# Kernel tuning notes

Measured on AMD Instinct MI355X. Metric: run time of the kernel, lower is better.

Reference implementation:

```python
"""Hybrid bidirectional encoder trunk: DEPTH interleaved layers, applied with the same weights to two request groups.

Layer l uses token mixer (l mod 2): even layers use dilated sliding-window attention (LongNet-style
mixture of dilations, denominator-weighted merge), odd layers use banded windowed grouped-query attention
with a learned per-head sink logit. Each mixer branch is widened Mamba-block style with a SiLU gate path.
Both use ALiBi. Every layer is adaLN-modulated by a per-sequence conditioning vector and post-normalised
with DeepNorm residual scaling: x <- LN(alpha*x + gate*mixer(x*(1+scale)+shift)).

Inputs : x_prompt (BATCH, SEQ, D_MODEL), x_sample (DEC_BATCH, DEC_SEQ, D_MODEL),
         c_prompt (BATCH, D_MODEL), c_sample (DEC_BATCH, D_MODEL), per-layer weights.
Outputs: (y_prompt (BATCH, SEQ, D_MODEL), y_sample (DEC_BATCH, DEC_SEQ, D_MODEL)).
"""
import jax, jax.numpy as jnp
from jax import lax
import numpy as np

D_MODEL = 1024
BATCH = 4
SEQ = 8192
DEPTH = 4
DEC_BATCH = 8
DEC_SEQ = 4096

N_MIXERS = 2
HEAD_DIM = 64
E_MIX = D_MODEL
A_GROUPS = ((128, 1), (512, 4), (2048, 16))
N_GROUPS_A = len(A_GROUPS)
H_A = E_MIX // HEAD_DIM
BLK_A = 64
QKV_A = 3 * N_GROUPS_A * E_MIX
IN_A = QKV_A + E_MIX
H_B = E_MIX // HEAD_DIM
KV_B = 4
REP_B = H_B // KV_B
WIN_B = 128
BLK_B = 128
DQ_B = H_B * HEAD_DIM
DKV_B = KV_B * HEAD_DIM
IN_B = DQ_B + 2 * DKV_B + E_MIX
N_LAYERS_A = (DEPTH + 1) // 2
N_LAYERS_B = DEPTH // 2
DEEPNORM_ALPHA = (2.0 * DEPTH) ** 0.25
DEEPNORM_BETA = (8.0 * DEPTH) ** -0.25
LN_EPS = 1e-5


def _alibi_slopes(n):
    return jnp.asarray(2.0 ** (-8.0 * np.arange(1, n + 1) / n), dtype=jnp.float32)


def _layernorm(h, g, b):
    h32 = h.astype(jnp.float32)
    mu = jnp.mean(h32, axis=-1, keepdims=True)
    var = jnp.mean(jnp.square(h32 - mu), axis=-1, keepdims=True)
    return ((h32 - mu) * lax.rsqrt(var + LN_EPS) * g.astype(jnp.float32) + b.astype(jnp.float32)).astype(h.dtype)


def _dilated_group(q, k, v, dil, n_side, slopes):
    """q,k,v: (B,S,H,Dh). Query t attends to t + dil*j, |j| <= n_side. Returns out (B,S,H,Dh) f32, lse (B,S,H)."""
    B, S, H, Dh = q.shape
    L = S // dil
    nb = -(-L // BLK_A)
    Lp = nb * BLK_A

    def to_res(t):
        t = t.reshape(B, L, dil, H, Dh).transpose(0, 2, 1, 3, 4)
        return jnp.pad(t, ((0, 0), (0, 0), (0, Lp - L), (0, 0), (0, 0)))

    def band(t):
        t = jnp.pad(t, ((0, 0), (0, 0), (BLK_A, BLK_A), (0, 0), (0, 0))).reshape(B, dil, nb + 2, BLK_A, H, Dh)
        return jnp.concatenate([t[:, :, :-2], t[:, :, 1:-1], t[:, :, 2:]], axis=3)

    qb = to_res(q).reshape(B, dil, nb, BLK_A, H, Dh)
    kb = band(to_res(k))
    vb = band(to_res(v))
    s = jnp.einsum('bgnqhd,bgnkhd->bgnhqk', qb, kb, preferred_element_type=jnp.float32) * (Dh ** -0.5)
    i = jnp.arange(BLK_A)[:, None]
    j = jnp.arange(3 * BLK_A)[None, :]
    rel = j - BLK_A - i
    kpos = jnp.arange(nb)[:, None, None] * BLK_A + (j - BLK_A)[None]
    valid = (jnp.abs(rel) <= n_side)[None] & (kpos >= 0) & (kpos < L)
    bias = -slopes[:, None, None] * (dil * jnp.abs(rel)).astype(jnp.float32)[None]
    s = jnp.where(valid[:, None], s + bias, -jnp.inf)
    m = jnp.max(s, axis=-1, keepdims=True)
    p = jnp.exp(s - m)
    den = jnp.sum(p, axis=-1, keepdims=True)
    o = jnp.einsum('bgnhqk,bgnkhd->bgnqhd', p / den, vb.astype(jnp.float32))
    lse = (m + jnp.log(den))[..., 0]
    o = o.reshape(B, dil, Lp, H, Dh)[:, :, :L].transpose(0, 2, 1, 3, 4).reshape(B, S, H, Dh)
    lse = lse.transpose(0, 1, 2, 4, 3).reshape(B, dil, Lp, H)[:, :, :L].transpose(0, 2, 1, 3).reshape(B, S, H)
    return o, lse


def _mixer_a(u, w_in, w_out):
    B, S, _ = u.shape
    proj = u @ w_in
    qkv = proj[..., :QKV_A].reshape(B, S, N_GROUPS_A, 3, H_A, HEAD_DIM)
    z = proj[..., QKV_A:]
    slopes = _alibi_slopes(H_A)
    outs, lses = [], []
    for g, (win, dil) in enumerate(A_GROUPS):
        o, l = _dilated_group(qkv[:, :, g, 0], qkv[:, :, g, 1], qkv[:, :, g, 2], dil, win // (2 * dil), slopes)
        outs.append(o)
        lses.append(l)
    wts = jax.nn.softmax(jnp.stack(lses), axis=0)[..., None]
    att = jnp.sum(wts * jnp.stack(outs), axis=0).reshape(B, S, E_MIX).astype(u.dtype)
    return (att * jax.nn.silu(z)) @ w_out


def _mixer_b(u, w_in, w_out, sink):
    B, S, _ = u.shape
    nb = S // BLK_B
    proj = u @ w_in
    q = proj[..., :DQ_B].reshape(B, nb, BLK_B, KV_B, REP_B, HEAD_DIM)
    k = proj[..., DQ_B:DQ_B + DKV_B].reshape(B, S, KV_B, HEAD_DIM)
    v = proj[..., DQ_B + DKV_B:DQ_B + 2 * DKV_B].reshape(B, S, KV_B, HEAD_DIM)
    z = proj[..., DQ_B + 2 * DKV_B:]

    def band(t):
        t = jnp.pad(t, ((0, 0), (BLK_B, BLK_B), (0, 0), (0, 0))).reshape(B, nb + 2, BLK_B, KV_B, HEAD_DIM)
        return jnp.concatenate([t[:, :-2], t[:, 1:-1], t[:, 2:]], axis=2)

    kb, vb = band(k), band(v)
    s = jnp.einsum('bnqgrd,bnkgd->bngrqk', q, kb, preferred_element_type=jnp.float32) * (HEAD_DIM ** -0.5)
    i = jnp.arange(BLK_B)[:, None]
    j = jnp.arange(3 * BLK_B)[None, :]
    rel = j - BLK_B - i
    kpos = jnp.arange(nb)[:, None, None] * BLK_B + (j - BLK_B)[None]
    valid = (jnp.abs(rel) <= WIN_B)[None] & (kpos >= 0) & (kpos < S)
    slopes = _alibi_slopes(H_B).reshape(KV_B, REP_B)
    bias = -slopes[:, :, None, None] * jnp.abs(rel).astype(jnp.float32)
    s = jnp.where(valid[:, None, None], s + bias, -jnp.inf)
    snk = sink.astype(jnp.float32).reshape(KV_B, REP_B)[:, :, None, None]
    m = jnp.maximum(jnp.max(s, axis=-1, keepdims=True), snk)
    p = jnp.exp(s - m)
    den = jnp.sum(p, axis=-1, keepdims=True) + jnp.exp(snk - m)
    o = jnp.einsum('bngrqk,bnkgd->bnqgrd', p / den, vb.astype(jnp.float32))
    o = o.reshape(B, S, E_MIX).astype(u.dtype)
    return (o * jax.nn.silu(z)) @ w_out


def _trunk(x, c, w_mod, b_mod, ln_g, ln_b, w_in_a, w_out_a, w_in_b, w_out_b, sink_b):
    for l in range(DEPTH):
        mod = jax.nn.silu(c) @ w_mod[l] + b_mod[l]
        shift, scale, gate = jnp.split(mod[:, None, :], 3, axis=-1)
        u = x * (1 + scale) + shift
        if l % N_MIXERS == 0:
            y = _mixer_a(u, w_in_a[l // N_MIXERS], w_out_a[l // N_MIXERS])
        else:
            y = _mixer_b(u, w_in_b[l // N_MIXERS], w_out_b[l // N_MIXERS], sink_b[l // N_MIXERS])
        x = _layernorm(DEEPNORM_ALPHA * x + gate * y, ln_g[l], ln_b[l])
    return x


def setup_inputs(seed: int = 0) -> dict:
    key = jax.random.key(seed)
    ks = jax.random.split(key, 15)
    f32 = jnp.float32
    d_sc = D_MODEL ** -0.5
    e_sc = E_MIX ** -0.5
    return {
        "x_prompt": jax.random.normal(ks[0], (BATCH, SEQ, D_MODEL), f32),
        "x_sample": jax.random.normal(ks[1], (DEC_BATCH, DEC_SEQ, D_MODEL), f32),
        "c_prompt": jax.random.normal(ks[2], (BATCH, D_MODEL), f32),
        "c_sample": jax.random.normal(ks[3], (DEC_BATCH, D_MODEL), f32),
        "w_mod": jax.random.normal(ks[4], (DEPTH, D_MODEL, 3 * D_MODEL), f32) * (0.5 * d_sc),
        "b_mod": jax.random.normal(ks[5], (DEPTH, 3 * D_MODEL), f32) * 0.01,
        "ln_g": 1.0 + 0.02 * jax.random.normal(ks[6], (DEPTH, D_MODEL), f32),
        "ln_b": 0.02 * jax.random.normal(ks[7], (DEPTH, D_MODEL), f32),
        "w_in_a": jax.random.normal(ks[8], (N_LAYERS_A, D_MODEL, IN_A), f32) * d_sc,
        "w_out_a": jax.random.normal(ks[9], (N_LAYERS_A, E_MIX, D_MODEL), f32) * (e_sc * DEEPNORM_BETA),
        "w_in_b": jax.random.normal(ks[10], (N_LAYERS_B, D_MODEL, IN_B), f32) * d_sc,
        "w_out_b": jax.random.normal(ks[11], (N_LAYERS_B, E_MIX, D_MODEL), f32) * (e_sc * DEEPNORM_BETA),
        "sink_b": jax.random.normal(ks[12], (N_LAYERS_B, H_B), f32),
    }


def reference(x_prompt, x_sample, c_prompt, c_sample, w_mod, b_mod, ln_g, ln_b,
              w_in_a, w_out_a, w_in_b, w_out_b, sink_b):
    y_prompt = _trunk(x_prompt, c_prompt, w_mod, b_mod, ln_g, ln_b, w_in_a, w_out_a, w_in_b, w_out_b, sink_b)
    y_sample = _trunk(x_sample, c_sample, w_mod, b_mod, ln_g, ln_b, w_in_a, w_out_a, w_in_b, w_out_b, sink_b)
    return (y_prompt, y_sample)
```

## Files before the change

kernel.hip:

```cpp
#include <hip/hip_runtime.h>
#include <hip/hip_cooperative_groups.h>
#include <cstdio>
#include <cstdint>
namespace cg = cooperative_groups;
namespace pg8 {
#define PG8_LAS __attribute__((address_space(3)))
typedef unsigned short bf16_t;
typedef short bf16x8 __attribute__((ext_vector_type(8)));
typedef float f32x4 __attribute__((ext_vector_type(4)));
typedef unsigned u32x4 __attribute__((ext_vector_type(4)));
constexpr int BM = 256, BK = 64, HALF = 128, HTB = HALF * BK * 2  , STAGE_BYTES = 8 * HTB, NXCD = 8, WGM = 8;

__host__ __device__ __forceinline__ int lds_byte(int r, int c) { const int st = (r >> 4) * 2 + (c >> 5), rr = r & 15, cc = c & 31, ob = rr * 64 + cc * 2; return st * 1024 + (ob ^ (((ob >> 9) & 1) << 5)); }
__host__ __device__ __forceinline__ void stage_rc(int b, int& R, int& C) { const int st = b / 1024, sb = b % 1024, swz = sb ^ (((sb >> 9) & 1) << 5); R = (st >> 1) * 16 + swz / 64; C = (st & 1) * 32 + (swz % 64) / 2; }
__host__ __device__ __forceinline__ int perm32(int rho) { const int n = rho >> 4, i = rho & 15; return 8 * (i >> 2) + 4 * n + (i & 3); }

struct Unit { int pm, pn; };
struct Gemm { const bf16_t* A; const bf16_t* Bt; int M, N, K; };

struct StaticOrder {
    int nM, nN, nwg, G, c;
    __host__ __device__ void init(int M, int N, int G_, int c_) { nM = M / BM; nN = N / BM; nwg = nM * nN; G = G_; c = c_; }
    __host__ __device__ bool next(int i, Unit& u) const {
        const long L = (long)i * G + c; if (L >= nwg) return false;
        int wgid = (int)L; { const int q = nwg / NXCD, r = nwg % NXCD, xcd = wgid % NXCD, off = wgid / NXCD; wgid = (xcd < r ? xcd * (q + 1) : r * (q + 1) + (xcd - r) * q) + off; }
        const int nig = WGM * nN, gid = wgid / nig, fm = gid * WGM, gsz = (nM - fm) < WGM ? (nM - fm) : WGM;
        u.pm = fm + ((wgid % nig) % gsz); u.pn = (wgid % nig) / gsz; return true;
    }
    __device__ __forceinline__ void a_ready(const Unit&) const {}
    __device__ __forceinline__ void done(const Unit&) const {}
};

__device__ __forceinline__ unsigned cvt_pk_bf16(float lo, float hi) { unsigned r; asm volatile("v_cvt_pk_bf16_f32 %0, %1, %2" : "=v"(r) : "v"(lo), "v"(hi)); return r; }
typedef float f32x2 __attribute__((ext_vector_type(2)));
__device__ __forceinline__ f32x2 gelu_pk(f32x2 v) {
    const f32x2 av = __builtin_elementwise_abs(v), d = av * 0.2316418882f + 1.0f;
    f32x2 t; t.x = __builtin_amdgcn_rcpf(d.x); t.y = __builtin_amdgcn_rcpf(d.y);
    f32x2 q = t * 0.5307027145f + (-0.7265760135f); q = q * t + 0.7107068705f; q = q * t + (-0.142248368f); q = q * t + 0.127414796f; q = q * t;
    const f32x2 s = (v * v) * (-0.72134752044f);
    f32x2 e; e.x = __builtin_amdgcn_exp2f(s.x); e.y = __builtin_amdgcn_exp2f(s.y);
    const f32x2 m = v * (q * e), r = v - m;
    f32x2 o; o.x = v.x < 0.f ? m.x : r.x; o.y = v.y < 0.f ? m.y : r.y; return o;
}

template <int ACT  > struct EpiBf16 {
    static constexpr bool PERM = true, AFTER_DRAIN = false; static_assert(ACT == 0 || ACT == 1, "EpiBf16: ACT is 0 (none) or 1 (gelu_pk)");
    bf16_t* O; int ldc; const float* bias; int split_cols; size_t split_stride; float scale0;
    __device__ __forceinline__ void operator()(const f32x4 (&acc)[2][2][4][2], const Unit& u, int wr, int wc, int fr, int fq) const {
        const int row0 = u.pm * BM + wr * 64 + fr; int colt = u.pn * BM; bf16_t* base = O;
        float sc = 1.f; if (split_cols) { const int t = colt / split_cols; base += (size_t)t * split_stride; colt -= t * split_cols; if (t == 0) sc = scale0; }
        const int col0 = colt + wc * 32 + 8 * fq, bcol0 = u.pn * BM + wc * 32 + 8 * fq;
        f32x4 bv[2][2];
#pragma unroll
        for (int bj = 0; bj < 2; ++bj)
#pragma unroll
            for (int n = 0; n < 2; ++n) bv[bj][n] = bias ? *(const f32x4*)(bias + bcol0 + bj * HALF + 4 * n) : (f32x4){0.f, 0.f, 0.f, 0.f};
#pragma unroll
        for (int ai = 0; ai < 2; ++ai)
#pragma unroll
            for (int m = 0; m < 4; ++m) { bf16_t* rowp = base + (size_t)(row0 + ai * HALF + m * 16) * ldc + col0;
#pragma unroll
                for (int bj = 0; bj < 2; ++bj) { f32x4 v0 = acc[ai][bj][m][0] + bv[bj][0], v1 = acc[ai][bj][m][1] + bv[bj][1];
                    if (ACT == 1) { f32x2 a = gelu_pk((f32x2){v0[0], v0[1]}), b = gelu_pk((f32x2){v0[2], v0[3]}), c = gelu_pk((f32x2){v1[0], v1[1]}), d = gelu_pk((f32x2){v1[2], v1[3]});
                        v0 = (f32x4){a.x, a.y, b.x, b.y}; v1 = (f32x4){c.x, c.y, d.x, d.y}; }
                    v0 = v0 * sc; v1 = v1 * sc; u32x4 w; w.x = cvt_pk_bf16(v0[0], v0[1]); w.y = cvt_pk_bf16(v0[2], v0[3]); w.z = cvt_pk_bf16(v1[0], v1[1]); w.w = cvt_pk_bf16(v1[2], v1[3]);
                    *(u32x4*)(rowp + bj * HALF) = w; } }
    }
};
struct EpiRes {
    static constexpr bool PERM = false, AFTER_DRAIN = false;
    const float* xa; const float* xb; float* out; const float* gate_base; float alpha;
    __device__ __forceinline__ void operator()(const f32x4 (&acc)[2][2][4][2], const Unit& u, int wr, int wc, int fr, int fq) const {
        const int rowt = u.pm * BM;
        const int b = rowt < 32768 ? (rowt >> 13) : 4 + ((rowt - 32768) >> 12);
        const float* xs = rowt < 32768 ? xa + (size_t)rowt * 1024 : xb + (size_t)(rowt - 32768) * 1024;
        float* os = out + (size_t)rowt * 1024;
        const float* gp = gate_base + b * 3072;
        const int col0 = u.pn * BM + wc * 32 + 4 * fq;
        f32x4 gv[2][2];
#pragma unroll
        for (int bj = 0; bj < 2; ++bj)
#pragma unroll
            for (int n = 0; n < 2; ++n) gv[bj][n] = *(const f32x4*)(gp + col0 + bj * HALF + n * 16);
#pragma unroll
        for (int ai = 0; ai < 2; ++ai)
#pragma unroll
            for (int m = 0; m < 4; ++m) { const size_t off = (size_t)(wr * 64 + fr + ai * HALF + m * 16) * 1024 + col0;
#pragma unroll
                for (int bj = 0; bj < 2; ++bj)
#pragma unroll
                    for (int n = 0; n < 2; ++n) { const f32x4 xv = *(const f32x4*)(xs + off + bj * HALF + n * 16);
                        *(f32x4*)(os + off + bj * HALF + n * 16) = xv * alpha + gv[bj][n] * acc[ai][bj][m][n]; } }
    }
};
template <class Epi, class Sched, bool ALIGN_EPI = false, bool SP2 = false>
__device__ __forceinline__ void gemm_phase(PG8_LAS unsigned char* lds, const Gemm g, const Sched& S, const Epi& E) {
    int tid_l = threadIdx.x; asm volatile("" : "+v"(tid_l));
    const int tid = tid_l, wid = __builtin_amdgcn_readfirstlane(tid >> 6), lane = tid & 63, wr = wid >> 2, wc = wid & 3, fr = lane & 15, fq = lane >> 4;
    const int K = g.K, nt = K / BK;
    unsigned voffA[2], voffB[2];
#pragma unroll
    for (int i = 0; i < 2; ++i) { int R, C; stage_rc(tid * 16 + i * 8192, R, C); const int Rb = Epi::PERM ? ((R & ~31) + perm32(R & 31)) : R;
        voffA[i] = (unsigned)(R * K + C) * 2u; voffB[i] = (unsigned)(Rb * K + C) * 2u; }
    const size_t kstep = (size_t)(BK * 2);
    const size_t hstep = (size_t)HALF * K * 2;
    const size_t tstep = 2 * hstep;
    const unsigned ldsw = (unsigned)wid * 1024u;
    const int aoff = lds_byte(wr * 64 + fr, fq * 8), boff = lds_byte(wc * 32 + fr, fq * 8);
#define PG8_SA(b, h) (((b) * 2 + (h)) * HTB)
#define PG8_SB(b, h) ((4 + (b) * 2 + (h)) * HTB)
#define PG8_STAGE(bufoff, gbase, voff) do { _Pragma("unroll") for (int _i = 0; _i < 2; ++_i) \
        __builtin_amdgcn_global_load_lds((const unsigned*)((const char*)(gbase) + (voff)[_i]), (PG8_LAS unsigned*)(lds + (bufoff) + ldsw + _i * 8192), 16, 0, 0); } while (0)
#define PG8_LDA(dst, b, h) do { _Pragma("unroll") for (int m = 0; m < 4; ++m) _Pragma("unroll") for (int k = 0; k < 2; ++k) dst[m][k] = *(const PG8_LAS bf16x8*)(lds + PG8_SA(b, h) + aoff + m * 2048 + k * 1024); } while (0)
#define PG8_LDB(dst, b, h) do { _Pragma("unroll") for (int n = 0; n < 2; ++n) _Pragma("unroll") for (int k = 0; k < 2; ++k) dst[n][k] = *(const PG8_LAS bf16x8*)(lds + PG8_SB(b, h) + boff + n * 2048 + k * 1024); } while (0)
#define PG8_MMA(ai, bj, At, Bt) do { __builtin_amdgcn_s_setprio(1); _Pragma("unroll") for (int m = 0; m < 4; ++m) _Pragma("unroll") for (int n = 0; n < 2; ++n) _Pragma("unroll") for (int k = 0; k < 2; ++k) \
        acc[ai][bj][m][n] = __builtin_amdgcn_mfma_f32_16x16x32_bf16(Bt[n][k], At[m][k], acc[ai][bj][m][n], 0, 0, 0); __builtin_amdgcn_s_setprio(0); } while (0)
#define PG8_WAIT_V(n) asm volatile("s_waitcnt vmcnt(" #n ")" ::: "memory")
#define PG8_WAIT_L(n) asm volatile("s_waitcnt lgkmcnt(" #n ")" ::: "memory")
#define PG8_BAR __builtin_amdgcn_s_barrier()
#define PG8_SCHED __builtin_amdgcn_sched_barrier(0)
    Unit cur, nxt; int ui = 0;
    if (!S.next(0, cur)) return;
    f32x4 acc[2][2][4][2];
#pragma unroll
    for (int a = 0; a < 2; ++a)
#pragma unroll
        for (int b = 0; b < 2; ++b)
#pragma unroll
            for (int m = 0; m < 4; ++m)
#pragma unroll
                for (int n = 0; n < 2; ++n) acc[a][b][m][n] = (f32x4){0.f, 0.f, 0.f, 0.f};
    bf16x8 At[4][2], B0[2][2], B1[2][2];
    const char* cA = (const char*)g.A + (size_t)cur.pm * tstep; const char* cB = (const char*)g.Bt + (size_t)cur.pn * tstep;
    S.a_ready(cur);
    if constexpr (SP2) {
        PG8_STAGE(PG8_SB(0, 0), cB, voffB); PG8_STAGE(PG8_SB(0, 1), cB + hstep, voffB); PG8_STAGE(PG8_SA(0, 0), cA, voffA); PG8_STAGE(PG8_SA(0, 1), cA + hstep, voffA);
        if (wr == 1) PG8_BAR;
        PG8_WAIT_V(2); PG8_BAR;
        PG8_STAGE(PG8_SB(1, 0), cB + kstep, voffB); PG8_STAGE(PG8_SA(1, 0), cA + kstep, voffA); PG8_STAGE(PG8_SB(1, 1), cB + hstep + kstep, voffB);
        PG8_WAIT_V(6); PG8_BAR;
    } else {
        PG8_STAGE(PG8_SB(0, 0), cB, voffB); PG8_STAGE(PG8_SA(0, 0), cA, voffA); PG8_STAGE(PG8_SB(0, 1), cB + hstep, voffB); PG8_STAGE(PG8_SA(0, 1), cA + hstep, voffA);
        if (wr == 1) PG8_BAR;
        PG8_WAIT_V(4); PG8_BAR;
        PG8_STAGE(PG8_SB(1, 0), cB + kstep, voffB); PG8_STAGE(PG8_SA(1, 0), cA + kstep, voffA); PG8_STAGE(PG8_SB(1, 1), cB + hstep + kstep, voffB);
        PG8_WAIT_V(6); PG8_BAR;
    }
    for (;;) {
        const bool has_next = S.next(ui + 1, nxt);
        const char* nA = has_next ? (const char*)g.A + (size_t)nxt.pm * tstep : cA; const char* nB = has_next ? (const char*)g.Bt + (size_t)nxt.pn * tstep : cB;
        for (int t = 0; t < nt; t += 2) {
            const bool last = (t == nt - 2);
            const char* a1 = cA + (size_t)(t + 1) * kstep;
            const char* a2 = last ? nA : cA + (size_t)(t + 2) * kstep; const char* b2 = last ? nB : cB + (size_t)(t + 2) * kstep;
            const char* a3 = a2 + kstep; const char* b3 = b2 + kstep;
            if (last && has_next) S.a_ready(nxt);
            if constexpr (SP2) {
            PG8_LDB(B0, 0, 0); PG8_LDB(B1, 0, 1); PG8_SCHED; PG8_LDA(At, 0, 0); PG8_STAGE(PG8_SA(1, 1), a1 + hstep, voffA);
            PG8_WAIT_V(8); PG8_WAIT_L(0); PG8_BAR; PG8_MMA(0, 0, At, B0); PG8_MMA(0, 1, At, B1); PG8_BAR; PG8_SCHED;
            PG8_LDA(At, 0, 1); PG8_STAGE(PG8_SB(0, 0), b2, voffB); PG8_STAGE(PG8_SB(0, 1), b2 + hstep, voffB); PG8_STAGE(PG8_SA(0, 0), a2, voffA);
            PG8_WAIT_V(8); PG8_WAIT_L(0); PG8_BAR; PG8_MMA(1, 0, At, B0); PG8_MMA(1, 1, At, B1); PG8_BAR; PG8_SCHED;
            PG8_LDB(B0, 1, 0); PG8_LDB(B1, 1, 1); PG8_SCHED; PG8_LDA(At, 1, 0); PG8_STAGE(PG8_SA(0, 1), a2 + hstep, voffA);
            PG8_WAIT_V(8); PG8_WAIT_L(0); PG8_BAR; PG8_MMA(0, 0, At, B0); PG8_MMA(0, 1, At, B1); PG8_BAR; PG8_SCHED;
            PG8_LDA(At, 1, 1); PG8_STAGE(PG8_SB(1, 0), b3, voffB); PG8_STAGE(PG8_SB(1, 1), b3 + hstep, voffB); PG8_STAGE(PG8_SA(1, 0), a3, voffA);
            PG8_WAIT_V(8); PG8_WAIT_L(0); PG8_BAR; PG8_MMA(1, 0, At, B0); PG8_MMA(1, 1, At, B1); PG8_BAR; PG8_SCHED;
            } else {
            PG8_LDB(B0, 0, 0); PG8_SCHED; PG8_LDA(At, 0, 0); PG8_STAGE(PG8_SA(1, 1), a1 + hstep, voffA);
            PG8_WAIT_L(8); PG8_BAR; PG8_WAIT_L(0); PG8_MMA(0, 0, At, B0); PG8_BAR; PG8_SCHED;
            PG8_LDB(B1, 0, 1); PG8_STAGE(PG8_SB(0, 0), b2, voffB);
            PG8_BAR; PG8_WAIT_L(0); PG8_MMA(0, 1, At, B1); PG8_BAR;
            PG8_LDA(At, 0, 1); PG8_STAGE(PG8_SA(0, 0), a2, voffA);
            PG8_BAR; PG8_WAIT_L(0); PG8_MMA(1, 0, At, B0); PG8_BAR; PG8_SCHED;
            PG8_STAGE(PG8_SB(0, 1), b2 + hstep, voffB);
            PG8_WAIT_V(6); PG8_BAR; PG8_MMA(1, 1, At, B1); PG8_BAR;
            PG8_LDB(B0, 1, 0); PG8_SCHED; PG8_LDA(At, 1, 0); PG8_STAGE(PG8_SA(0, 1), a2 + hstep, voffA);
            PG8_WAIT_L(8); PG8_BAR; PG8_WAIT_L(0); PG8_MMA(0, 0, At, B0); PG8_BAR; PG8_SCHED;
            PG8_LDB(B1, 1, 1); PG8_STAGE(PG8_SB(1, 0), b3, voffB);
            PG8_BAR; PG8_WAIT_L(0); PG8_MMA(0, 1, At, B1); PG8_BAR;
            PG8_LDA(At, 1, 1); PG8_STAGE(PG8_SA(1, 0), a3, voffA);
            PG8_BAR; PG8_WAIT_L(0); PG8_MMA(1, 0, At, B0); PG8_BAR; PG8_SCHED;
            PG8_STAGE(PG8_SB(1, 1), b3 + hstep, voffB);
            PG8_WAIT_V(6); PG8_BAR; PG8_MMA(1, 1, At, B1); PG8_BAR;
            }
        }
        if constexpr (ALIGN_EPI) { if (wr == 0) PG8_BAR; }
        if constexpr (!Epi::AFTER_DRAIN) { E(acc, cur, wr, wc, fr, fq); S.done(cur); }
        if (!has_next) break;
#pragma unroll
        for (int a = 0; a < 2; ++a)
#pragma unroll
            for (int b = 0; b < 2; ++b)
#pragma unroll
                for (int m = 0; m < 4; ++m)
#pragma unroll
                    for (int n = 0; n < 2; ++n) acc[a][b][m][n] = (f32x4){0.f, 0.f, 0.f, 0.f};
        cur = nxt; cA = nA; cB = nB; ++ui;
        if constexpr (ALIGN_EPI) { if (wr == 1) PG8_BAR; }
    }
    PG8_WAIT_V(0);
    if constexpr (!ALIGN_EPI) { if (wr == 0) PG8_BAR; }
    PG8_BAR;
    if constexpr (Epi::AFTER_DRAIN) { E.fused(acc, cur, wr, wc, fr, fq, lds, wid, lane); S.done(cur); }
#undef PG8_SA
#undef PG8_SB
#undef PG8_STAGE
#undef PG8_LDA
#undef PG8_LDB
#undef PG8_MMA
#undef PG8_WAIT_V
#undef PG8_WAIT_L
#undef PG8_BAR
#undef PG8_SCHED
}
}
constexpr int DM = 1024, NTOK = 65536, NPROMPT = 32768, NB = 12, DEPTH = 4;
constexpr int IN_A = 10240, IN_B = 2560;
constexpr int CH_A = 8192, NCH_A = 8, CH_B = 32768, NCH_B = 2;
constexpr float LN_EPS = 1e-5f;
constexpr float LOG2E = 1.4426950408889634f;
constexpr float CSCALE = 0.125f * LOG2E;
constexpr size_t MiB = 1u << 20;
constexpr size_t WS_MOD = 0, CTL_ZERO_BYTES = 1 * MiB;
constexpr size_t WS_BAR = 640 * 1024;
constexpr size_t WS_WINA = 2 * MiB;
constexpr size_t WS_WOUTA = 42 * MiB;
constexpr size_t WS_WINB = 46 * MiB;
constexpr size_t WS_WOUTB = 56 * MiB;
constexpr size_t WS_U = 64 * MiB;
constexpr size_t WS_ATT = 192 * MiB;
constexpr size_t WS_PROJ = 320 * MiB;
constexpr size_t WS_END = 480 * MiB;
constexpr int LDS_BYTES = 147456;
constexpr int NWAVES = 8;

#define LAS __attribute__((address_space(3)))
typedef unsigned short bf16_t;
typedef short bf16x8 __attribute__((ext_vector_type(8)));
typedef short s16x4 __attribute__((ext_vector_type(4)));
typedef float f32x4 __attribute__((ext_vector_type(4)));
typedef float f32x2 __attribute__((ext_vector_type(2)));
typedef unsigned u32x4 __attribute__((ext_vector_type(4)));
typedef unsigned u32x2 __attribute__((ext_vector_type(2)));
typedef __bf16 bf16x2_t __attribute__((ext_vector_type(2)));
typedef short v4i16_t __attribute__((ext_vector_type(4)));

__device__ __forceinline__ unsigned cvtpk(float lo, float hi) { f32x2 v = {lo, hi}; bf16x2_t b = __builtin_convertvector(v, bf16x2_t); return __builtin_bit_cast(unsigned, b); }
__device__ __forceinline__ float bf_lo(unsigned w) { return __uint_as_float(w << 16); }
__device__ __forceinline__ float bf_hi(unsigned w) { return __uint_as_float(w & 0xffff0000u); }
__device__ __forceinline__ float silu_f(float z) { return z / (1.f + __expf(-z)); }
__device__ __forceinline__ int batch_of_row(int row) { return row < NPROMPT ? (row >> 13) : 4 + ((row - NPROMPT) >> 12); }
__device__ __forceinline__ float wave_sum(float v) {
#pragma unroll
    for (int o = 1; o < 64; o <<= 1) v += __shfl_xor(v, o);
    return v;
}

#define XB_TMO      128
#define XB_XCNT(j)  (256  + 64 * (j))
#define XB_XSUB(j)  (1280 + 64 * (j))
#define XB_XGEN(j)  (2304 + 64 * (j))
#define XB_TOP      3328
#define XB_TOPGEN   3392
#define XCD_BAR_WORDS 3456
#define XB_SPIN_CAP (1u << 18)

__device__ __forceinline__ unsigned xb_ld(unsigned* p)              { return __hip_atomic_load(p, __ATOMIC_RELAXED, __HIP_MEMORY_SCOPE_AGENT); }
__device__ __forceinline__ unsigned xb_add(unsigned* p, unsigned v) { return __hip_atomic_fetch_add(p, v, __ATOMIC_RELAXED, __HIP_MEMORY_SCOPE_AGENT); }
__device__ __forceinline__ unsigned xb_xcc_id() { return (unsigned)__builtin_amdgcn_s_getreg((3 << 11) | 20) & 0xFu; }
#define XB_SPIN(cond, bar) do { unsigned _sp = 0; while (cond) { __builtin_amdgcn_s_sleep(1); \
    if ((++_sp & 255u) == 0u) { if (xb_ld(&(bar)[XB_TMO])) break; if (_sp > XB_SPIN_CAP) { atomicAdd(&(bar)[XB_TMO], 1u); break; } } } } while (0)

struct XcdBarrier {
    unsigned* bar; unsigned x;
    volatile LAS unsigned* st;
};

__device__ __forceinline__ XcdBarrier xcd_barrier_post(unsigned* bar, volatile LAS unsigned* st) {
    XcdBarrier b; b.bar = bar; b.x = xb_xcc_id(); b.st = st;
    if (threadIdx.x == 0) (void)xb_add(&bar[XB_XCNT(b.x)], 1u);
    return b;
}
__device__ __forceinline__ void xcd_barrier_complete(unsigned* bar, unsigned x, unsigned& nloc, unsigned& nx) {
    const unsigned G = gridDim.x * gridDim.y * gridDim.z;
    unsigned sum, cnt, mine, sp = 0u;
    for (;;) {
        sum = 0u; cnt = 0u; mine = 0u;
#pragma unroll
        for (unsigned j = 0; j < 16; ++j) { const unsigned c = xb_ld(&bar[XB_XCNT(j)]); sum += c; cnt += (c > 0u) ? 1u : 0u; mine = (j == x) ? c : mine; }
        if (sum == G) break;
        __builtin_amdgcn_s_sleep(1);
        if ((++sp & 255u) == 0u) { if (xb_ld(&bar[XB_TMO])) break; if (sp > XB_SPIN_CAP) { atomicAdd(&bar[XB_TMO], 1u); break; } }
    }
    nloc = mine > 0u ? mine : 1u; nx = cnt > 0u ? cnt : 1u;
}

__device__ __forceinline__ void xcd_barrier(const XcdBarrier& b) {
    asm volatile("s_waitcnt vmcnt(0)" ::: "memory");
    __syncthreads();
    if (threadIdx.x == 0) {
        unsigned* bar = b.bar;
        __builtin_amdgcn_s_waitcnt(0);
        unsigned nloc = b.st[0], nx = b.st[1];
        if (nloc == 0u) { xcd_barrier_complete(bar, b.x, nloc, nx); b.st[0] = nloc; b.st[1] = nx; }
        const unsigned old = xb_add(&bar[XB_XSUB(b.x)], 1u);
        const unsigned gen = old / nloc;
        if (old + 1u == (gen + 1u) * nloc) {
            __builtin_amdgcn_fence(__ATOMIC_RELEASE, "agent");
            asm volatile("s_waitcnt vmcnt(0)" ::: "memory");
            const unsigned og = xb_add(&bar[XB_TOP], 1u);
            const unsigned tg = og / nx;
            if (og + 1u == (tg + 1u) * nx) xb_add(&bar[XB_TOPGEN], 1u);
            else XB_SPIN(xb_ld(&bar[XB_TOPGEN]) == tg, bar);
            __builtin_amdgcn_fence(__ATOMIC_ACQUIRE, "agent");
            xb_add(&bar[XB_XGEN(b.x)], 1u);
            asm volatile("s_waitcnt vmcnt(0)" ::: "memory");
        } else {
            XB_SPIN(xb_ld(&bar[XB_XGEN(b.x)]) == gen, bar);
            __builtin_amdgcn_fence(__ATOMIC_ACQUIRE, "agent");
            asm volatile("s_waitcnt vmcnt(0)" ::: "memory");
        }
    }
    __syncthreads();
}

__device__ __forceinline__ void sm_step(const f32x4 (&sa)[2], float rb, float lo, float hi, float slope2, LAS unsigned char* vb, float& m, float& l, f32x4 (&o)[4]) {
    float sc[8];
#pragma unroll
    for (int t_ = 0; t_ < 2; ++t_)
#pragma unroll
        for (int r = 0; r < 4; ++r) {
            const float relf = rb + (float)(16 * t_ + r);
            const float v = fmaf(-slope2, fabsf(relf), sa[t_][r] * CSCALE);
            sc[4 * t_ + r] = (relf >= lo && relf <= hi) ? v : -1e30f;
        }
    float mx = fmaxf(fmaxf(fmaxf(sc[0], sc[1]), fmaxf(sc[2], sc[3])), fmaxf(fmaxf(sc[4], sc[5]), fmaxf(sc[6], sc[7])));
    mx = fmaxf(mx, __shfl_xor(mx, 16)); mx = fmaxf(mx, __shfl_xor(mx, 32));
    const float mn = fmaxf(m, mx), alpha = __builtin_amdgcn_exp2f(m - mn); m = mn;
    float ps = 0.f;
#pragma unroll
    for (int k = 0; k < 8; ++k) { sc[k] = __builtin_amdgcn_exp2f(sc[k] - mn); ps += sc[k]; }
    l = l * alpha + ps;
#pragma unroll
    for (int n = 0; n < 4; ++n) o[n] = o[n] * alpha;
    u32x4 pw; pw.x = cvtpk(sc[0], sc[1]); pw.y = cvtpk(sc[2], sc[3]); pw.z = cvtpk(sc[4], sc[5]); pw.w = cvtpk(sc[6], sc[7]);
    const bf16x8 pb = __builtin_bit_cast(bf16x8, pw);
#pragma unroll
    for (int n = 0; n < 4; ++n) {
        const s16x4 v0 = __builtin_bit_cast(s16x4, __builtin_amdgcn_ds_read_tr16_b64_v4i16((LAS v4i16_t*)(vb + n * 32)));
        const s16x4 v1 = __builtin_bit_cast(s16x4, __builtin_amdgcn_ds_read_tr16_b64_v4i16((LAS v4i16_t*)(vb + n * 32 + 2560)));
        const bf16x8 va = (bf16x8){v0[0], v0[1], v0[2], v0[3], v1[0], v1[1], v1[2], v1[3]};
        o[n] = __builtin_amdgcn_mfma_f32_16x16x32_bf16(va, pb, o[n], 0, 0, 0);
    }
}
template <int D_, int NS, int QSTEP, int NSTEPS>
__device__ __forceinline__ void group_pass(const bf16_t* __restrict__ Pq, const bf16_t* __restrict__ Pk, const bf16_t* __restrict__ Pv, int pitch, int S, int t0, int tq,
                                           float slope2, LAS unsigned char* vl, int lane, float& m, float& l, f32x4 (&o)[4]) {
    const int i = lane & 15, g = lane >> 4;
    bf16x8 qb[2];
#pragma unroll
    for (int s = 0; s < 2; ++s) qb[s] = *(const bf16x8*)(Pq + (size_t)tq * pitch + 8 * g + 32 * s);
    const float relbase = (float)(-NS + 4 * g - QSTEP * i);
    const int lo_i = -(tq / D_), hi_i = (S - 1 - tq) / D_;
    const float lo = (float)(lo_i > -NS ? lo_i : -NS), hi = (float)(hi_i < NS ? hi_i : NS);
    const int vk = lane >> 3, vc = lane & 7;
    const bf16_t* kp = Pk + 8 * g;
    const bf16_t* vp = Pv + 8 * vc;
    LAS unsigned char* vw = vl + vk * 160 + vc * 16;
    LAS unsigned char* vb = vl + (4 * g + ((lane & 15) >> 2)) * 160 + 8 * (lane & 3);
    bf16x8 kn[2][2]; u32x4 vn[4];
#define ATT_LOAD(st_) do { \
        _Pragma("unroll") for (int t_ = 0; t_ < 2; ++t_) { int tk = t0 + D_ * (32 * (st_) + 16 * t_ + i - NS); tk = tk < 0 ? 0 : (tk > S - 1 ? S - 1 : tk); \
            _Pragma("unroll") for (int s = 0; s < 2; ++s) kn[t_][s] = *(const bf16x8*)(kp + (size_t)tk * pitch + 32 * s); } \
        _Pragma("unroll") for (int c = 0; c < 4; ++c) { int tk = t0 + D_ * (32 * (st_) + 8 * c + vk - NS); tk = tk < 0 ? 0 : (tk > S - 1 ? S - 1 : tk); \
            vn[c] = *(const u32x4*)(vp + (size_t)tk * pitch); } } while (0)
    ATT_LOAD(0);
#pragma unroll 1
    for (int st = 0; st < NSTEPS; ++st) {
        bf16x8 kc[2][2]; u32x4 vcur[4];
#pragma unroll
        for (int t_ = 0; t_ < 2; ++t_)
#pragma unroll
            for (int s = 0; s < 2; ++s) kc[t_][s] = kn[t_][s];
#pragma unroll
        for (int c = 0; c < 4; ++c) vcur[c] = vn[c];
        if (st + 1 < NSTEPS) ATT_LOAD(st + 1);
#pragma unroll
        for (int c = 0; c < 4; ++c) *(LAS u32x4*)(vw + c * 1280) = vcur[c];
        f32x4 sa[2];
#pragma unroll
        for (int t_ = 0; t_ < 2; ++t_) {
            sa[t_] = __builtin_amdgcn_mfma_f32_16x16x32_bf16(kc[t_][0], qb[0], (f32x4){0.f, 0.f, 0.f, 0.f}, 0, 0, 0);
            sa[t_] = __builtin_amdgcn_mfma_f32_16x16x32_bf16(kc[t_][1], qb[1], sa[t_], 0, 0, 0);
        }
        sm_step(sa, relbase + (float)(32 * st), lo, hi, slope2, vb, m, l, o);
    }
#undef ATT_LOAD
}
constexpr int KROW = 144, VROW = 160, WROWS = 416;
constexpr int WIN_K = 0, WIN_V = WROWS * KROW, WIN_BYTES = WROWS * (KROW + VROW);
template <int NS, int QSTEP, int NSTEPS>
__device__ __forceinline__ void group_pass_lds(const bf16_t* __restrict__ Pq, int pitch, int S, int tq, float slope2, LAS unsigned char* Kl, LAS unsigned char* Vl,
                                               int lane, float& m, float& l, f32x4 (&o)[4]) {
    const int i = lane & 15, g = lane >> 4;
    bf16x8 qb[2];
#pragma unroll
    for (int s = 0; s < 2; ++s) qb[s] = *(const bf16x8*)(Pq + (size_t)tq * pitch + 8 * g + 32 * s);
    const float relbase = (float)(-NS + 4 * g - QSTEP * i);
    const int lo_i = -tq, hi_i = S - 1 - tq;
    const float lo = (float)(lo_i > -NS ? lo_i : -NS), hi = (float)(hi_i < NS ? hi_i : NS);
    LAS unsigned char* kb = Kl + i * KROW + 16 * g;
    LAS unsigned char* vb = Vl + (4 * g + ((lane & 15) >> 2)) * VROW + 8 * (lane & 3);
#pragma unroll 1
    for (int st = 0; st < NSTEPS; ++st) {
        f32x4 sa[2];
#pragma unroll
        for (int t_ = 0; t_ < 2; ++t_) {
            const bf16x8 k0 = *(LAS bf16x8*)(kb + (32 * st + 16 * t_) * KROW), k1 = *(LAS bf16x8*)(kb + (32 * st + 16 * t_) * KROW + 64);
            sa[t_] = __builtin_amdgcn_mfma_f32_16x16x32_bf16(k0, qb[0], (f32x4){0.f, 0.f, 0.f, 0.f}, 0, 0, 0);
            sa[t_] = __builtin_amdgcn_mfma_f32_16x16x32_bf16(k1, qb[1], sa[t_], 0, 0, 0);
        }
        sm_step(sa, relbase + (float)(32 * st), lo, hi, slope2, vb + 32 * st * VROW, m, l, o);
    }
}
__device__ __forceinline__ void stage_window(const bf16_t* __restrict__ Pk, const bf16_t* __restrict__ Pv, int pitch, int S, int w0, LAS unsigned char* lds, int tid) {
    u32x4 kr[7], vr[7];
#pragma unroll
    for (int j = 0; j < 7; ++j) { const int e = tid + 512 * j, row = e >> 3, ch = e & 7; int tk = w0 + row; tk = tk < 0 ? 0 : (tk > S - 1 ? S - 1 : tk);
        if (e < WROWS * 8) { kr[j] = *(const u32x4*)(Pk + (size_t)tk * pitch + ch * 8); vr[j] = *(const u32x4*)(Pv + (size_t)tk * pitch + ch * 8); } }
#pragma unroll
    for (int j = 0; j < 7; ++j) { const int e = tid + 512 * j, row = e >> 3, ch = e & 7;
        if (e < WROWS * 8) { *(LAS u32x4*)(lds + WIN_K + row * KROW + ch * 16) = kr[j]; *(LAS u32x4*)(lds + WIN_V + row * VROW + ch * 16) = vr[j]; } }
}

__device__ __forceinline__ void attn_store(const bf16_t* __restrict__ Pz, int pitch, int tq, bf16_t* __restrict__ orow0  , int lane, float l, const f32x4 (&o)[4]) {
    const int g = lane >> 4;
    float lt = l + __shfl_xor(l, 16); lt = lt + __shfl_xor(lt, 32);
    const float inv = 1.f / lt;
#pragma unroll
    for (int n = 0; n < 4; ++n) {
        const u32x2 zw = *(const u32x2*)(Pz + (size_t)tq * pitch + 16 * n + 4 * g);
        const float a0 = o[n][0] * inv * silu_f(bf_lo(zw.x)), a1 = o[n][1] * inv * silu_f(bf_hi(zw.x));
        const float a2 = o[n][2] * inv * silu_f(bf_lo(zw.y)), a3 = o[n][3] * inv * silu_f(bf_hi(zw.y));
        u32x2 w; w.x = cvtpk(a0, a1); w.y = cvtpk(a2, a3);
        *(u32x2*)(orow0 + (size_t)tq * 1024 + 16 * n + 4 * g) = w;
    }
}

__device__ __forceinline__ void attn_a_phase(const bf16_t* P, bf16_t* A, int S, LAS unsigned char* lds, int wave, int lane_in, int tid_in) {
    int lane = lane_in, tid = tid_in; asm volatile("" : "+v"(lane), "+v"(tid));
    LAS unsigned char* vl = lds + wave * 5120;
    for (int bu = blockIdx.x; bu < 512; bu += gridDim.x) {
        const int tile = bu >> 4, h = bu & 15;
        const int tc0 = tile * 256, seq0 = (tc0 / S) * S, T = tc0 - seq0;
        const bf16_t* Ps = P + (size_t)seq0 * IN_A + h * 64;
        const float slope = __builtin_amdgcn_exp2f(-0.5f * (float)(h + 1)) * LOG2E;
        __syncthreads();
        stage_window(Ps + 1024, Ps + 2048, IN_A, S, T - 64, lds, tid);
        __syncthreads();
        float m[2], l[2]; f32x4 o[2][4];
#pragma unroll
        for (int it = 0; it < 2; ++it) {
            const int res = wave + 8 * it, tq = T + res + 16 * (lane & 15);
            m[it] = -1e30f; l[it] = 0.f;
#pragma unroll
            for (int n = 0; n < 4; ++n) o[it][n] = (f32x4){0.f, 0.f, 0.f, 0.f};
            group_pass_lds<64, 16, 12>(Ps, IN_A, S, tq, slope, lds + WIN_K + res * KROW, lds + WIN_V + res * VROW, lane, m[it], l[it], o[it]);
        }
        __syncthreads();
#pragma unroll
        for (int it = 0; it < 2; ++it) {
            const int res = wave + 8 * it, t0 = T + res, tq = t0 + 16 * (lane & 15);
            group_pass<4, 64, 4, 6>(Ps + 3072, Ps + 4096, Ps + 5120, IN_A, S, t0, tq, slope * 4.f, vl, lane, m[it], l[it], o[it]);
            group_pass<16, 64, 1, 5>(Ps + 6144, Ps + 7168, Ps + 8192, IN_A, S, t0, tq, slope * 16.f, vl, lane, m[it], l[it], o[it]);
            attn_store(Ps + 9216, IN_A, tq, A + (size_t)seq0 * 1024 + h * 64, lane, l[it], o[it]);
        }
    }
}
__device__ __forceinline__ void attn_b_phase(const bf16_t* P, bf16_t* A, int S, const float* sink, LAS unsigned char* lds, int wave, int lane_in, int tid_in) {
    int lane = lane_in, tid = tid_in; asm volatile("" : "+v"(lane), "+v"(tid));
    for (int bu = blockIdx.x; bu < 1024; bu += gridDim.x) {
        const int tile = bu >> 2, kvh = bu & 3;
        const int tc0 = tile * 128, seq0 = (tc0 / S) * S, T = tc0 - seq0;
        const bf16_t* Ps = P + (size_t)seq0 * IN_B;
        __syncthreads();
        stage_window(Ps + 1024 + kvh * 64, Ps + 1280 + kvh * 64, IN_B, S, T - 128, lds, tid);
        __syncthreads();
#pragma unroll 1
        for (int it = 0; it < 4; ++it) {
            const int h = kvh * 4 + it, sub = wave, t0 = T + 16 * sub, tq = t0 + (lane & 15);
            const float slope = __builtin_amdgcn_exp2f(-0.5f * (float)(h + 1)) * LOG2E;
            float m = sink[h] * LOG2E, l = (lane < 16) ? 1.f : 0.f; f32x4 o[4];
#pragma unroll
            for (int n = 0; n < 4; ++n) o[n] = (f32x4){0.f, 0.f, 0.f, 0.f};
            group_pass_lds<128, 1, 9>(Ps + h * 64, IN_B, S, tq, slope, lds + WIN_K + 16 * sub * KROW, lds + WIN_V + 16 * sub * VROW, lane, m, l, o);
            attn_store(Ps + 1536 + h * 64, IN_B, tq, A + (size_t)seq0 * 1024 + h * 64, lane, l, o);
        }
    }
}

__device__ __forceinline__ unsigned f2bf(float f) { unsigned u = __builtin_bit_cast(unsigned, f); return (u + 0x7fffu + ((u >> 16) & 1u)) >> 16; }
__device__ __forceinline__ unsigned pk2(float lo, float hi) { return f2bf(lo) | (f2bf(hi) << 16); }
__device__ __forceinline__ void transpose_item(const float* __restrict__ W, int K, int N, bf16_t* __restrict__ WT, LAS float* scr, int item, int lane) {
    const int nblk = N / 32, kb = item / nblk, nb = item % nblk, k0 = 64 * kb, n0 = 32 * nb;
#pragma unroll 8
    for (int i = 0; i < 32; ++i) { const int kk = 2 * i + (lane >> 5); scr[kk * 33 + (lane & 31)] = W[(size_t)(k0 + kk) * N + n0 + (lane & 31)]; }
    asm volatile("s_waitcnt lgkmcnt(0)" ::: "memory");
    const int c = lane & 7;
#pragma unroll
    for (int j = 0; j < 4; ++j) { const int n = (lane >> 3) + 8 * j; const LAS float* s = scr + (8 * c) * 33 + n;
        u32x4 o; o.x = pk2(s[0 * 33], s[1 * 33]); o.y = pk2(s[2 * 33], s[3 * 33]); o.z = pk2(s[4 * 33], s[5 * 33]); o.w = pk2(s[6 * 33], s[7 * 33]);
        *(u32x4*)(WT + (size_t)(n0 + n) * K + k0 + 8 * c) = o; }
    asm volatile("s_waitcnt lgkmcnt(0)" ::: "memory");
}

struct Args {
    const float *x_prompt, *x_sample, *c_prompt, *c_sample, *w_mod, *b_mod, *ln_g, *ln_b, *w_in_a, *w_out_a, *w_in_b, *w_out_b, *sink_b;
    float* out; unsigned char* ws; int ph_lo, ph_hi;
};

__global__ void __launch_bounds__(NWAVES * 64, 2) mk_fwd(Args a) {
    extern __shared__ __attribute__((aligned(16))) unsigned char lds_raw[];
    LAS unsigned char* lds = (LAS unsigned char*)lds_raw;
    cg::grid_group grid = cg::this_grid();
    const int tid = threadIdx.x, lane = tid & 63, wave = __builtin_amdgcn_readfirstlane(tid >> 6);
    const int G = gridDim.x, gw = blockIdx.x * NWAVES + wave, NGW = G * NWAVES;
    unsigned char* ws = a.ws;
    float* mod = (float*)(ws + WS_MOD);
    bf16_t* WinA = (bf16_t*)(ws + WS_WINA); bf16_t* WoutA = (bf16_t*)(ws + WS_WOUTA); bf16_t* WinB = (bf16_t*)(ws + WS_WINB); bf16_t* WoutB = (bf16_t*)(ws + WS_WOUTB);
    bf16_t* U = (bf16_t*)(ws + WS_U); bf16_t* ATT = (bf16_t*)(ws + WS_ATT); bf16_t* PROJ = (bf16_t*)(ws + WS_PROJ);
    volatile LAS unsigned* bst = (volatile LAS unsigned*)(lds + 131072 + 64);
    if (tid < 2) bst[tid] = 0u;
    __syncthreads();
    XcdBarrier bar; bar.bar = (unsigned*)(ws + WS_BAR); bar.x = 0; bar.st = bst;
    if (a.ph_hi - a.ph_lo > 1) bar = xcd_barrier_post((unsigned*)(ws + WS_BAR), bst);
    int pc = 0;
#define RUN() (a.ph_lo <= pc && pc < a.ph_hi)
#define SEAM() do { if (a.ph_lo <= pc && pc + 1 < a.ph_hi) { if (pc == 0) grid.sync(); else xcd_barrier(bar); } ++pc; } while (0)

    if (RUN()) {
        LAS float* scr = (LAS float*)(lds + wave * 16384);
        constexpr int I_INA = 16 * (IN_A / 32), I_OUT = 16 * 32, I_INB = 16 * (IN_B / 32);
        constexpr int NITEMS = 2 * I_INA + 2 * I_OUT + 2 * I_INB + 2 * I_OUT;
        for (int it = gw; it < NITEMS; it += NGW) {
            int r = it;
            if (r < 2 * I_INA) { const int li = r / I_INA; transpose_item(a.w_in_a + (size_t)li * DM * IN_A, DM, IN_A, WinA + (size_t)li * IN_A * DM, scr, r % I_INA, lane); continue; } r -= 2 * I_INA;
            if (r < 2 * I_OUT) { const int li = r / I_OUT; transpose_item(a.w_out_a + (size_t)li * DM * DM, DM, DM, WoutA + (size_t)li * DM * DM, scr, r % I_OUT, lane); continue; } r -= 2 * I_OUT;
            if (r < 2 * I_INB) { const int li = r / I_INB; transpose_item(a.w_in_b + (size_t)li * DM * IN_B, DM, IN_B, WinB + (size_t)li * IN_B * DM, scr, r % I_INB, lane); continue; } r -= 2 * I_INB;
            { const int li = r / I_OUT; transpose_item(a.w_out_b + (size_t)li * DM * DM, DM, DM, WoutB + (size_t)li * DM * DM, scr, r % I_OUT, lane); }
        }
        __syncthreads();
        LAS float* sc = (LAS float*)lds;
        for (int item = blockIdx.x; item < 192; item += G) {
            const int l = item / 48, r = item % 48, cgp = r >> 3, ks = r & 7;
            __syncthreads();
            for (int e = tid; e < NB * 128; e += NWAVES * 64) { const int b = e >> 7, k = ks * 128 + (e & 127);
                const float cv = b < 4 ? a.c_prompt[b * DM + k] : a.c_sample[(b - 4) * DM + k]; sc[e] = silu_f(cv); }
            __syncthreads();
            const int col = cgp * 512 + tid;
            float acc[NB];
#pragma unroll
            for (int b = 0; b < NB; ++b) acc[b] = 0.f;
            const float* wp = a.w_mod + ((size_t)l * DM + ks * 128) * 3072 + col;
#pragma unroll 4
            for (int k = 0; k < 128; ++k) { const float w = wp[(size_t)k * 3072];
#pragma unroll
                for (int b = 0; b < NB; ++b) acc[b] = fmaf(sc[b * 128 + k], w, acc[b]); }
            const float bias = (ks == 0) ? a.b_mod[l * 3072 + col] : 0.f;
#pragma unroll
            for (int b = 0; b < NB; ++b) atomicAdd(mod + ((size_t)l * NB + b) * 3072 + col, acc[b] + bias);
        }
    }
    SEAM();

    if (RUN()) {
        for (int row = gw; row < NTOK; row += NGW) {
            const int b = batch_of_row(row);
            const float* xr = row < NPROMPT ? a.x_prompt + (size_t)row * DM : a.x_sample + (size_t)(row - NPROMPT) * DM;
            const float* mp = mod + (size_t)b * 3072;
#pragma unroll
            for (int j = 0; j < 4; ++j) { const int c = 4 * lane + 256 * j;
                const f32x4 xv = *(const f32x4*)(xr + c), sh = *(const f32x4*)(mp + c), scl = *(const f32x4*)(mp + 1024 + c);
                const f32x4 uv = xv * (scl + 1.f) + sh;
                u32x2 w; w.x = cvtpk(uv[0], uv[1]); w.y = cvtpk(uv[2], uv[3]);
                *(u32x2*)(U + (size_t)row * DM + c) = w; }
        }
    }
    SEAM();

#pragma unroll 1
    for (int l = 0; l < DEPTH; ++l) {
        const bool isA = (l & 1) == 0; const int li = l >> 1;
        const int nch = isA ? NCH_A : NCH_B, chrows = isA ? CH_A : CH_B, ncols = isA ? IN_A : IN_B;
        const bf16_t* Win = isA ? WinA + (size_t)li * IN_A * DM : WinB + (size_t)li * IN_B * DM;
        const bf16_t* Wout = isA ? WoutA + (size_t)li * DM * DM : WoutB + (size_t)li * DM * DM;
#pragma unroll 1
        for (int c = 0; c < nch; ++c) {
            if (RUN()) {
                pg8::Gemm g{U + (size_t)c * chrows * DM, Win, chrows, ncols, DM}; pg8::StaticOrder S; S.init(chrows, ncols, G, (int)blockIdx.x);
                pg8::EpiBf16<0> E{PROJ, ncols, nullptr, 0, 0, 1.f};
#ifndef NO_GEMM_IN
                pg8::gemm_phase<pg8::EpiBf16<0>, pg8::StaticOrder, true, true>(lds, g, S, E);
#endif
            }
            SEAM();
            if (RUN()) {
                const int row0 = c * chrows; const int S_ = row0 < NPROMPT ? 8192 : 4096;
#ifndef NO_ATT
                if (isA) attn_a_phase(PROJ, ATT + (size_t)row0 * DM, S_, lds, wave, lane, tid);
                else attn_b_phase(PROJ, ATT + (size_t)row0 * DM, S_, a.sink_b + li * 16, lds, wave, lane, tid);
#endif
            }
            SEAM();
        }
        if (RUN()) {
            pg8::Gemm g{ATT, Wout, NTOK, DM, DM}; pg8::StaticOrder S; S.init(NTOK, DM, G, (int)blockIdx.x);
            pg8::EpiRes E{l == 0 ? a.x_prompt : a.out, l == 0 ? a.x_sample : a.out + (size_t)NPROMPT * DM, a.out, mod + (size_t)l * NB * 3072 + 2048, 1.681792830507429f};
#ifndef NO_GEMM_OUT
            pg8::gemm_phase<pg8::EpiRes, pg8::StaticOrder, true, true>(lds, g, S, E);
#endif
        }
        SEAM();
        if (RUN()) {
            const float* gam = a.ln_g + l * DM; const float* bet = a.ln_b + l * DM;
            for (int row = gw; row < NTOK; row += NGW) {
                float* xr = a.out + (size_t)row * DM;
                f32x4 v[4]; float s = 0.f;
#pragma unroll
                for (int j = 0; j < 4; ++j) { v[j] = *(const f32x4*)(xr + 4 * lane + 256 * j); s += (v[j][0] + v[j][1]) + (v[j][2] + v[j][3]); }
                const float mean = wave_sum(s) * (1.f / DM); float s2 = 0.f;
#pragma unroll
                for (int j = 0; j < 4; ++j) { v[j] = v[j] - mean; s2 += (v[j][0] * v[j][0] + v[j][1] * v[j][1]) + (v[j][2] * v[j][2] + v[j][3] * v[j][3]); }
                const float rstd = 1.f / sqrtf(wave_sum(s2) * (1.f / DM) + LN_EPS);
                const int b = batch_of_row(row);
                const float* mp = mod + ((size_t)(l + 1) * NB + b) * 3072;
#pragma unroll
                for (int j = 0; j < 4; ++j) { const int cc = 4 * lane + 256 * j;
                    const f32x4 xo = v[j] * rstd * *(const f32x4*)(gam + cc) + *(const f32x4*)(bet + cc);
                    *(f32x4*)(xr + cc) = xo;
                    if (l + 1 < DEPTH) { const f32x4 sh = *(const f32x4*)(mp + cc), scl = *(const f32x4*)(mp + 1024 + cc); const f32x4 uv = xo * (scl + 1.f) + sh;
                        u32x2 w; w.x = cvtpk(uv[0], uv[1]); w.y = cvtpk(uv[2], uv[3]); *(u32x2*)(U + (size_t)row * DM + cc) = w; } }
            }
        }
        SEAM();
    }
#undef RUN
#undef SEAM
}

constexpr int N_PHASES = 2 + 2 * (2 * NCH_A + 2) + 2 * (2 * NCH_B + 2);
#ifndef ONE_LAUNCH
#define ONE_LAUNCH 1
#endif

extern "C" void kernel_launch(void* const* d_in, const int* in_sizes, int n_in, void* d_out, int out_size, void* d_ws, size_t ws_size, hipStream_t stream) {
    static int grid = 0;
    if (grid == 0) {
        if (n_in != 13 || out_size != NTOK * DM || ws_size < WS_END) { fprintf(stderr, "kernel_launch: unexpected shapes (n_in %d, out %d, ws %zu)\n", n_in, out_size, ws_size); grid = -1; return; }
        int dev = 0, cus = 0, per_cu = 0;
        (void)hipGetDevice(&dev); (void)hipDeviceGetAttribute(&cus, hipDeviceAttributeMultiprocessorCount, dev);
        if (hipFuncSetAttribute((const void*)mk_fwd, hipFuncAttributeMaxDynamicSharedMemorySize, LDS_BYTES) != hipSuccess) { fprintf(stderr, "kernel_launch: hipFuncSetAttribute failed\n"); grid = -1; return; }
        if (hipOccupancyMaxActiveBlocksPerMultiprocessor(&per_cu, (const void*)mk_fwd, NWAVES * 64, LDS_BYTES) != hipSuccess || per_cu < 1) per_cu = 1;
        (void)hipGetLastError();
        if (cus <= 0) cus = 256;
        grid = cus * per_cu;
    }
    if (grid < 0) return;
    (void)hipMemsetAsync((char*)d_ws + WS_MOD, 0, CTL_ZERO_BYTES, stream);
    Args a{};
    a.x_prompt = (const float*)d_in[0]; a.x_sample = (const float*)d_in[1]; a.c_prompt = (const float*)d_in[2]; a.c_sample = (const float*)d_in[3];
    a.w_mod = (const float*)d_in[4]; a.b_mod = (const float*)d_in[5]; a.ln_g = (const float*)d_in[6]; a.ln_b = (const float*)d_in[7];
    a.w_in_a = (const float*)d_in[8]; a.w_out_a = (const float*)d_in[9]; a.w_in_b = (const float*)d_in[10]; a.w_out_b = (const float*)d_in[11]; a.sink_b = (const float*)d_in[12];
    a.out = (float*)d_out; a.ws = (unsigned char*)d_ws;
#if ONE_LAUNCH
    a.ph_lo = 0; a.ph_hi = N_PHASES;
    void* params[] = {&a};
    hipError_t e = hipLaunchCooperativeKernel((const void*)mk_fwd, dim3(grid), dim3(NWAVES * 64), params, LDS_BYTES, stream);
    if (e != hipSuccess) fprintf(stderr, "kernel_launch: cooperative launch failed: %s (grid %d)\n", hipGetErrorString(e), grid);
#else
    for (int k = 0; k < N_PHASES; ++k) { a.ph_lo = k; a.ph_hi = k + 1; hipLaunchKernelGGL(mk_fwd, dim3(grid), dim3(NWAVES * 64), LDS_BYTES, stream, a); }
#endif
}
```

Measured before the change: 7.459 ms.

## Interleave query tiles in attention passes, share K/V across GQA heads, lazy rescale

Attention inner loops are restructured so each wave processes two query tiles (or two heads sharing a KV head) at once. Shared K/V fragments are reused across the heads of a GQA group, and the per-wave V scratch is doubled. The softmax scale is folded into the input-projection GEMM epilogue. Softmax skips masking on interior blocks and only rescales when the running max grows by a threshold. Unsigned 32-bit offsets replace size_t address math, and lane/tid are recomputed from hardware lane ids to reduce register pressure. This trades more live registers and LDS for more MFMA overlap and fewer loads.

```diff
diff --git a/kernel.hip b/kernel.hip
--- a/kernel.hip
+++ b/kernel.hip
@@ -3,6 +3,7 @@
 #include <cstdio>
 #include <cstdint>
 namespace cg = cooperative_groups;
+__device__ __forceinline__ int hw_lane() { return (int)__builtin_amdgcn_mbcnt_hi(~0u, __builtin_amdgcn_mbcnt_lo(~0u, 0u)); }
 namespace pg8 {
 #define PG8_LAS __attribute__((address_space(3)))
 typedef unsigned short bf16_t;
@@ -45,10 +46,11 @@
 
 template <int ACT  > struct EpiBf16 {
     static constexpr bool PERM = true, AFTER_DRAIN = false; static_assert(ACT == 0 || ACT == 1, "EpiBf16: ACT is 0 (none) or 1 (gelu_pk)");
-    bf16_t* O; int ldc; const float* bias; int split_cols; size_t split_stride; float scale0;
+    bf16_t* O; int ldc; const float* bias; int split_cols; size_t split_stride; float scale0; int qmode;
     __device__ __forceinline__ void operator()(const f32x4 (&acc)[2][2][4][2], const Unit& u, int wr, int wc, int fr, int fq) const {
         const int row0 = u.pm * BM + wr * 64 + fr; int colt = u.pn * BM; bf16_t* base = O;
         float sc = 1.f; if (split_cols) { const int t = colt / split_cols; base += (size_t)t * split_stride; colt -= t * split_cols; if (t == 0) sc = scale0; }
+        { const int blk = u.pn >> 2; if ((qmode == 1 && blk < 9 && (blk % 3) == 0) || (qmode == 2 && blk == 0)) sc = scale0; }
         const int col0 = colt + wc * 32 + 8 * fq, bcol0 = u.pn * BM + wc * 32 + 8 * fq;
         f32x4 bv[2][2];
 #pragma unroll
@@ -94,8 +96,8 @@
     }
 };
 template <class Epi, class Sched, bool ALIGN_EPI = false, bool SP2 = false>
-__device__ __forceinline__ void gemm_phase(PG8_LAS unsigned char* lds, const Gemm g, const Sched& S, const Epi& E) {
-    int tid_l = threadIdx.x; asm volatile("" : "+v"(tid_l));
+__device__ __forceinline__ void gemm_phase(PG8_LAS unsigned char* lds, const Gemm g, const Sched& S, const Epi& E, int wave_in) {
+    int tid_l = wave_in * 64 + hw_lane(); asm volatile("" : "+v"(tid_l));
     const int tid = tid_l, wid = __builtin_amdgcn_readfirstlane(tid >> 6), lane = tid & 63, wr = wid >> 2, wc = wid & 3, fr = lane & 15, fq = lane >> 4;
     const int K = g.K, nt = K / BK;
     unsigned voffA[2], voffB[2];
@@ -286,7 +288,8 @@
     for (;;) {
         sum = 0u; cnt = 0u; mine = 0u;
 #pragma unroll
-        for (unsigned j = 0; j < 16; ++j) { const unsigned c = xb_ld(&bar[XB_XCNT(j)]); sum += c; cnt += (c > 0u) ? 1u : 0u; mine = (j == x) ? c : mine; }
+        for (unsigned j = 0; j < 16; ++j) { const unsigned c = xb_ld(&bar[XB_XCNT(j)]); sum += c; cnt += (c > 0u) ? 1u : 0u; }
+        mine = xb_ld(&bar[XB_XCNT(x)]);
         if (sum == G) break;
         __builtin_amdgcn_s_sleep(1);
         if ((++sp & 255u) == 0u) { if (xb_ld(&bar[XB_TMO])) break; if (sp > XB_SPIN_CAP) { atomicAdd(&bar[XB_TMO], 1u); break; } }
@@ -323,110 +326,175 @@
     __syncthreads();
 }
 
-__device__ __forceinline__ void sm_step(const f32x4 (&sa)[2], float rb, float lo, float hi, float slope2, LAS unsigned char* vb, float& m, float& l, f32x4 (&o)[4]) {
+__device__ __forceinline__ float q4_max(float v) {
+    auto r = __builtin_amdgcn_permlane16_swap(__float_as_uint(v), __float_as_uint(v), false, false); v = fmaxf(__uint_as_float(r[0]), __uint_as_float(r[1]));
+    auto q = __builtin_amdgcn_permlane32_swap(__float_as_uint(v), __float_as_uint(v), false, false); return fmaxf(__uint_as_float(q[0]), __uint_as_float(q[1]));
+}
+__device__ __forceinline__ float q4_sum(float v) {
+    auto r = __builtin_amdgcn_permlane16_swap(__float_as_uint(v), __float_as_uint(v), false, false); v = __uint_as_float(r[0]) + __uint_as_float(r[1]);
+    auto q = __builtin_amdgcn_permlane32_swap(__float_as_uint(v), __float_as_uint(v), false, false); return __uint_as_float(q[0]) + __uint_as_float(q[1]);
+}
+__device__ __forceinline__ bf16x8 sm_soft(const f32x4 (&sa)[2], float rb, float lo, float hi, float slope2, bool fast, float& m, float& l, f32x4 (&o)[4]) {
     float sc[8];
-#pragma unroll
-    for (int t_ = 0; t_ < 2; ++t_)
-#pragma unroll
-        for (int r = 0; r < 4; ++r) {
-            const float relf = rb + (float)(16 * t_ + r);
-            const float v = fmaf(-slope2, fabsf(relf), sa[t_][r] * CSCALE);
-            sc[4 * t_ + r] = (relf >= lo && relf <= hi) ? v : -1e30f;
-        }
+    if (fast) {
+#pragma unroll
+        for (int t_ = 0; t_ < 2; ++t_)
+#pragma unroll
+            for (int r = 0; r < 4; ++r) sc[4 * t_ + r] = fmaf(-slope2, fabsf(rb + (float)(16 * t_ + r)), sa[t_][r]);
+    } else {
+#pragma unroll
+        for (int t_ = 0; t_ < 2; ++t_)
+#pragma unroll
+            for (int r = 0; r < 4; ++r) {
+                const float relf = rb + (float)(16 * t_ + r);
+                const float v = fmaf(-slope2, fabsf(relf), sa[t_][r]);
+                sc[4 * t_ + r] = (relf >= lo && relf <= hi) ? v : -1e30f;
+            }
+    }
     float mx = fmaxf(fmaxf(fmaxf(sc[0], sc[1]), fmaxf(sc[2], sc[3])), fmaxf(fmaxf(sc[4], sc[5]), fmaxf(sc[6], sc[7])));
-    mx = fmaxf(mx, __shfl_xor(mx, 16)); mx = fmaxf(mx, __shfl_xor(mx, 32));
-    const float mn = fmaxf(m, mx), alpha = __builtin_amdgcn_exp2f(m - mn); m = mn;
+    mx = q4_max(mx);
+    if (__any(mx > m + 8.f)) {
+        const float mn = fmaxf(m, mx), alpha = __builtin_amdgcn_exp2f(m - mn); m = mn;
+        l = l * alpha;
+#pragma unroll
+        for (int n = 0; n < 4; ++n) o[n] = o[n] * alpha;
+    }
     float ps = 0.f;
 #pragma unroll
-    for (int k = 0; k < 8; ++k) { sc[k] = __builtin_amdgcn_exp2f(sc[k] - mn); ps += sc[k]; }
-    l = l * alpha + ps;
-#pragma unroll
-    for (int n = 0; n < 4; ++n) o[n] = o[n] * alpha;
+    for (int k = 0; k < 8; ++k) { sc[k] = __builtin_amdgcn_exp2f(sc[k] - m); ps += sc[k]; }
+    l += ps;
     u32x4 pw; pw.x = cvtpk(sc[0], sc[1]); pw.y = cvtpk(sc[2], sc[3]); pw.z = cvtpk(sc[4], sc[5]); pw.w = cvtpk(sc[6], sc[7]);
-    const bf16x8 pb = __builtin_bit_cast(bf16x8, pw);
+    return __builtin_bit_cast(bf16x8, pw);
+}
+__device__ __forceinline__ void load_vfrag(LAS unsigned char* vb, bf16x8 (&va)[4]) {
 #pragma unroll
     for (int n = 0; n < 4; ++n) {
         const s16x4 v0 = __builtin_bit_cast(s16x4, __builtin_amdgcn_ds_read_tr16_b64_v4i16((LAS v4i16_t*)(vb + n * 32)));
         const s16x4 v1 = __builtin_bit_cast(s16x4, __builtin_amdgcn_ds_read_tr16_b64_v4i16((LAS v4i16_t*)(vb + n * 32 + 2560)));
-        const bf16x8 va = (bf16x8){v0[0], v0[1], v0[2], v0[3], v1[0], v1[1], v1[2], v1[3]};
-        o[n] = __builtin_amdgcn_mfma_f32_16x16x32_bf16(va, pb, o[n], 0, 0, 0);
-    }
-}
-template <int D_, int NS, int QSTEP, int NSTEPS>
-__device__ __forceinline__ void group_pass(const bf16_t* __restrict__ Pq, const bf16_t* __restrict__ Pk, const bf16_t* __restrict__ Pv, int pitch, int S, int t0, int tq,
-                                           float slope2, LAS unsigned char* vl, int lane, float& m, float& l, f32x4 (&o)[4]) {
+        va[n] = (bf16x8){v0[0], v0[1], v0[2], v0[3], v1[0], v1[1], v1[2], v1[3]};
+    }
+}
+__device__ __forceinline__ void pv_step(const bf16x8 (&va)[4], bf16x8 pb, f32x4 (&o)[4]) {
+#pragma unroll
+    for (int n = 0; n < 4; ++n) o[n] = __builtin_amdgcn_mfma_f32_16x16x32_bf16(va[n], pb, o[n], 0, 0, 0);
+}
+template <int D_, int NS, int QSTEP, int NSTEPS, int NI>
+__device__ __forceinline__ void group_pass(const bf16_t* __restrict__ Pq, const bf16_t* __restrict__ Pk, const bf16_t* __restrict__ Pv, int pitch, int S, const int (&t0)[NI], const int (&tq)[NI],
+                                           float slope2, LAS unsigned char* vl  , int lane, float (&m)[NI], float (&l)[NI], f32x4 (&o)[NI][4]) {
     const int i = lane & 15, g = lane >> 4;
-    bf16x8 qb[2];
-#pragma unroll
-    for (int s = 0; s < 2; ++s) qb[s] = *(const bf16x8*)(Pq + (size_t)tq * pitch + 8 * g + 32 * s);
+    bf16x8 qb[NI][2]; float lo[NI], hi[NI];
+#pragma unroll
+    for (int x = 0; x < NI; ++x) {
+#pragma unroll
+        for (int s = 0; s < 2; ++s) qb[x][s] = *(const bf16x8*)((const char*)Pq + (unsigned)(tq[x] * pitch + 8 * g) * 2u + 64 * s);
+        const int lo_i = -(tq[x] / D_), hi_i = (S - 1 - tq[x]) / D_;
+        lo[x] = (float)(lo_i > -NS ? lo_i : -NS); hi[x] = (float)(hi_i < NS ? hi_i : NS);
+    }
     const float relbase = (float)(-NS + 4 * g - QSTEP * i);
-    const int lo_i = -(tq / D_), hi_i = (S - 1 - tq) / D_;
-    const float lo = (float)(lo_i > -NS ? lo_i : -NS), hi = (float)(hi_i < NS ? hi_i : NS);
     const int vk = lane >> 3, vc = lane & 7;
-    const bf16_t* kp = Pk + 8 * g;
-    const bf16_t* vp = Pv + 8 * vc;
     LAS unsigned char* vw = vl + vk * 160 + vc * 16;
     LAS unsigned char* vb = vl + (4 * g + ((lane & 15) >> 2)) * 160 + 8 * (lane & 3);
-    bf16x8 kn[2][2]; u32x4 vn[4];
-#define ATT_LOAD(st_) do { \
-        _Pragma("unroll") for (int t_ = 0; t_ < 2; ++t_) { int tk = t0 + D_ * (32 * (st_) + 16 * t_ + i - NS); tk = tk < 0 ? 0 : (tk > S - 1 ? S - 1 : tk); \
-            _Pragma("unroll") for (int s = 0; s < 2; ++s) kn[t_][s] = *(const bf16x8*)(kp + (size_t)tk * pitch + 32 * s); } \
-        _Pragma("unroll") for (int c = 0; c < 4; ++c) { int tk = t0 + D_ * (32 * (st_) + 8 * c + vk - NS); tk = tk < 0 ? 0 : (tk > S - 1 ? S - 1 : tk); \
-            vn[c] = *(const u32x4*)(vp + (size_t)tk * pitch); } } while (0)
+    bf16x8 kn[NI][2][2]; u32x4 vn[NI][4];
+    int kof[NI], vof[NI];
+#pragma unroll
+    for (int x = 0; x < NI; ++x) { kof[x] = ((t0[x] + D_ * (i - NS)) * pitch + 8 * g) * 2; vof[x] = ((t0[x] + D_ * (vk - NS)) * pitch + 8 * vc) * 2; }
+    const int sstride = 32 * D_ * pitch * 2, tstride = 16 * D_ * pitch * 2, cstride = 8 * D_ * pitch * 2;
+#define ATT_INR(x, st_) (t0[x] + D_ * (32 * (st_) - NS) >= 0 && t0[x] + D_ * (32 * (st_) + 31 - NS) <= S - 1)
+#define ATT_LOAD(st_) do { _Pragma("unroll") for (int x = 0; x < NI; ++x) { \
+        if (ATT_INR(x, st_)) { \
+            _Pragma("unroll") for (int t_ = 0; t_ < 2; ++t_) _Pragma("unroll") for (int s = 0; s < 2; ++s) kn[x][t_][s] = *(const bf16x8*)((const char*)Pk + (unsigned)(kof[x] + (st_) * sstride + t_ * tstride) + 64 * s); \
+            _Pragma("unroll") for (int c = 0; c < 4; ++c) vn[x][c] = *(const u32x4*)((const char*)Pv + (unsigned)(vof[x] + (st_) * sstride + c * cstride)); \
+        } else { \
+        _Pragma("unroll") for (int t_ = 0; t_ < 2; ++t_) { int tk = t0[x] + D_ * (32 * (st_) + 16 * t_ + i - NS); tk = tk < 0 ? 0 : (tk > S - 1 ? S - 1 : tk); \
+            const unsigned ko = (unsigned)(tk * pitch + 8 * g) * 2u; \
+            _Pragma("unroll") for (int s = 0; s < 2; ++s) kn[x][t_][s] = *(const bf16x8*)((const char*)Pk + ko + 64 * s); } \
+        _Pragma("unroll") for (int c = 0; c < 4; ++c) { int tk = t0[x] + D_ * (32 * (st_) + 8 * c + vk - NS); tk = tk < 0 ? 0 : (tk > S - 1 ? S - 1 : tk); \
+            vn[x][c] = *(const u32x4*)((const char*)Pv + (unsigned)(tk * pitch + 8 * vc) * 2u); } } } } while (0)
     ATT_LOAD(0);
 #pragma unroll 1
     for (int st = 0; st < NSTEPS; ++st) {
-        bf16x8 kc[2][2]; u32x4 vcur[4];
-#pragma unroll
-        for (int t_ = 0; t_ < 2; ++t_)
-#pragma unroll
-            for (int s = 0; s < 2; ++s) kc[t_][s] = kn[t_][s];
-#pragma unroll
-        for (int c = 0; c < 4; ++c) vcur[c] = vn[c];
+        f32x4 sa[NI][2]; bf16x8 va[NI][4]; bf16x8 pb[NI];
+        const bool interior = (32 * st - NS - 15 * QSTEP >= -NS) && (32 * st + 31 - NS <= NS);
+        bool fast[NI];
+#pragma unroll
+        for (int x = 0; x < NI; ++x) {
+            fast[x] = interior && ATT_INR(x, st);
+#pragma unroll
+            for (int c = 0; c < 4; ++c) *(LAS u32x4*)(vw + x * 5120 + c * 1280) = vn[x][c];
+#pragma unroll
+            for (int t_ = 0; t_ < 2; ++t_) {
+                sa[x][t_] = __builtin_amdgcn_mfma_f32_16x16x32_bf16(kn[x][t_][0], qb[x][0], (f32x4){0.f, 0.f, 0.f, 0.f}, 0, 0, 0);
+                sa[x][t_] = __builtin_amdgcn_mfma_f32_16x16x32_bf16(kn[x][t_][1], qb[x][1], sa[x][t_], 0, 0, 0);
+            }
+        }
         if (st + 1 < NSTEPS) ATT_LOAD(st + 1);
 #pragma unroll
-        for (int c = 0; c < 4; ++c) *(LAS u32x4*)(vw + c * 1280) = vcur[c];
-        f32x4 sa[2];
-#pragma unroll
-        for (int t_ = 0; t_ < 2; ++t_) {
-            sa[t_] = __builtin_amdgcn_mfma_f32_16x16x32_bf16(kc[t_][0], qb[0], (f32x4){0.f, 0.f, 0.f, 0.f}, 0, 0, 0);
-            sa[t_] = __builtin_amdgcn_mfma_f32_16x16x32_bf16(kc[t_][1], qb[1], sa[t_], 0, 0, 0);
-        }
-        sm_step(sa, relbase + (float)(32 * st), lo, hi, slope2, vb, m, l, o);
-    }
+        for (int x = 0; x < NI; ++x) pb[x] = sm_soft(sa[x], relbase + (float)(32 * st), lo[x], hi[x], slope2, fast[x], m[x], l[x], o[x]);
+#pragma unroll
+        for (int x = 0; x < NI; ++x) load_vfrag(vb + x * 5120, va[x]);
+#pragma unroll
+        for (int x = 0; x < NI; ++x) pv_step(va[x], pb[x], o[x]);
+    }
+#undef ATT_INR
 #undef ATT_LOAD
 }
 constexpr int KROW = 144, VROW = 160, WROWS = 416;
 constexpr int WIN_K = 0, WIN_V = WROWS * KROW, WIN_BYTES = WROWS * (KROW + VROW);
-template <int NS, int QSTEP, int NSTEPS>
-__device__ __forceinline__ void group_pass_lds(const bf16_t* __restrict__ Pq, int pitch, int S, int tq, float slope2, LAS unsigned char* Kl, LAS unsigned char* Vl,
-                                               int lane, float& m, float& l, f32x4 (&o)[4]) {
+template <int NS, int QSTEP, int NSTEPS, int NI, bool SHARED>
+__device__ __forceinline__ void group_pass_lds(const bf16_t* const (&Pq)[NI], int pitch, int S, const int (&tq)[NI], const float (&slope2)[NI], LAS unsigned char* win, const int (&row0)[NI], const int (&tb)[NI],
+                                               int lane, float (&m)[NI], float (&l)[NI], f32x4 (&o)[NI][4]) {
     const int i = lane & 15, g = lane >> 4;
-    bf16x8 qb[2];
-#pragma unroll
-    for (int s = 0; s < 2; ++s) qb[s] = *(const bf16x8*)(Pq + (size_t)tq * pitch + 8 * g + 32 * s);
+    bf16x8 qb[NI][2]; float lo[NI], hi[NI];
+    LAS unsigned char* kb[NI]; LAS unsigned char* vb[NI];
+#pragma unroll
+    for (int x = 0; x < NI; ++x) {
+#pragma unroll
+        for (int s = 0; s < 2; ++s) qb[x][s] = *(const bf16x8*)((const char*)Pq[x] + (unsigned)(tq[x] * pitch + 8 * g) * 2u + 64 * s);
+        const int lo_i = -tq[x], hi_i = S - 1 - tq[x];
+        lo[x] = (float)(lo_i > -NS ? lo_i : -NS); hi[x] = (float)(hi_i < NS ? hi_i : NS);
+        kb[x] = win + WIN_K + (row0[x] + i) * KROW + 16 * g;
+        vb[x] = win + WIN_V + (row0[x] + 4 * g + ((lane & 15) >> 2)) * VROW + 8 * (lane & 3);
+    }
     const float relbase = (float)(-NS + 4 * g - QSTEP * i);
-    const int lo_i = -tq, hi_i = S - 1 - tq;
-    const float lo = (float)(lo_i > -NS ? lo_i : -NS), hi = (float)(hi_i < NS ? hi_i : NS);
-    LAS unsigned char* kb = Kl + i * KROW + 16 * g;
-    LAS unsigned char* vb = Vl + (4 * g + ((lane & 15) >> 2)) * VROW + 8 * (lane & 3);
 #pragma unroll 1
     for (int st = 0; st < NSTEPS; ++st) {
-        f32x4 sa[2];
-#pragma unroll
-        for (int t_ = 0; t_ < 2; ++t_) {
-            const bf16x8 k0 = *(LAS bf16x8*)(kb + (32 * st + 16 * t_) * KROW), k1 = *(LAS bf16x8*)(kb + (32 * st + 16 * t_) * KROW + 64);
-            sa[t_] = __builtin_amdgcn_mfma_f32_16x16x32_bf16(k0, qb[0], (f32x4){0.f, 0.f, 0.f, 0.f}, 0, 0, 0);
-            sa[t_] = __builtin_amdgcn_mfma_f32_16x16x32_bf16(k1, qb[1], sa[t_], 0, 0, 0);
-        }
-        sm_step(sa, relbase + (float)(32 * st), lo, hi, slope2, vb + 32 * st * VROW, m, l, o);
+        f32x4 sa[NI][2]; bf16x8 va[NI][4]; bf16x8 pb[NI];
+        const bool interior = (32 * st - NS - 15 * QSTEP >= -NS) && (32 * st + 31 - NS <= NS);
+        bool fast[NI];
+#pragma unroll
+        for (int x = 0; x < NI; ++x) fast[x] = interior && (tb[x] + 32 * st - NS >= 0) && (tb[x] + 32 * st + 31 - NS <= S - 1);
+#pragma unroll
+        for (int x = 0; x < NI; ++x) {
+            if (!SHARED || x == 0) {
+                bf16x8 kf[2][2];
+#pragma unroll
+                for (int t_ = 0; t_ < 2; ++t_) { kf[t_][0] = *(LAS bf16x8*)(kb[x] + (32 * st + 16 * t_) * KROW); kf[t_][1] = *(LAS bf16x8*)(kb[x] + (32 * st + 16 * t_) * KROW + 64); }
+                if (SHARED) load_vfrag(vb[x] + 32 * st * VROW, va[x]);
+#pragma unroll
+                for (int y = 0; y < NI; ++y) if (y == x || (SHARED && x == 0)) {
+#pragma unroll
+                    for (int t_ = 0; t_ < 2; ++t_) {
+                        sa[y][t_] = __builtin_amdgcn_mfma_f32_16x16x32_bf16(kf[t_][0], qb[y][0], (f32x4){0.f, 0.f, 0.f, 0.f}, 0, 0, 0);
+                        sa[y][t_] = __builtin_amdgcn_mfma_f32_16x16x32_bf16(kf[t_][1], qb[y][1], sa[y][t_], 0, 0, 0);
+                    }
+                }
+            }
+        }
+#pragma unroll
+        for (int x = 0; x < NI; ++x) pb[x] = sm_soft(sa[x], relbase + (float)(32 * st), lo[x], hi[x], slope2[x], fast[x], m[x], l[x], o[x]);
+        if (!SHARED) {
+#pragma unroll
+            for (int x = 0; x < NI; ++x) load_vfrag(vb[x] + 32 * st * VROW, va[x]);
+        }
+#pragma unroll
+        for (int x = 0; x < NI; ++x) pv_step(va[SHARED ? 0 : x], pb[x], o[x]);
     }
 }
 __device__ __forceinline__ void stage_window(const bf16_t* __restrict__ Pk, const bf16_t* __restrict__ Pv, int pitch, int S, int w0, LAS unsigned char* lds, int tid) {
     u32x4 kr[7], vr[7];
 #pragma unroll
     for (int j = 0; j < 7; ++j) { const int e = tid + 512 * j, row = e >> 3, ch = e & 7; int tk = w0 + row; tk = tk < 0 ? 0 : (tk > S - 1 ? S - 1 : tk);
-        if (e < WROWS * 8) { kr[j] = *(const u32x4*)(Pk + (size_t)tk * pitch + ch * 8); vr[j] = *(const u32x4*)(Pv + (size_t)tk * pitch + ch * 8); } }
+        if (e < WROWS * 8) { const unsigned off = (unsigned)(tk * pitch + ch * 8) * 2u; kr[j] = *(const u32x4*)((const char*)Pk + off); vr[j] = *(const u32x4*)((const char*)Pv + off); } }
 #pragma unroll
     for (int j = 0; j < 7; ++j) { const int e = tid + 512 * j, row = e >> 3, ch = e & 7;
         if (e < WROWS * 8) { *(LAS u32x4*)(lds + WIN_K + row * KROW + ch * 16) = kr[j]; *(LAS u32x4*)(lds + WIN_V + row * VROW + ch * 16) = vr[j]; } }
@@ -434,8 +502,7 @@
 
 __device__ __forceinline__ void attn_store(const bf16_t* __restrict__ Pz, int pitch, int tq, bf16_t* __restrict__ orow0  , int lane, float l, const f32x4 (&o)[4]) {
     const int g = lane >> 4;
-    float lt = l + __shfl_xor(l, 16); lt = lt + __shfl_xor(lt, 32);
-    const float inv = 1.f / lt;
+    const float inv = 1.f / q4_sum(l);
 #pragma unroll
     for (int n = 0; n < 4; ++n) {
         const u32x2 zw = *(const u32x2*)(Pz + (size_t)tq * pitch + 16 * n + 4 * g);
@@ -448,7 +515,7 @@
 
 __device__ __forceinline__ void attn_a_phase(const bf16_t* P, bf16_t* A, int S, LAS unsigned char* lds, int wave, int lane_in, int tid_in) {
     int lane = lane_in, tid = tid_in; asm volatile("" : "+v"(lane), "+v"(tid));
-    LAS unsigned char* vl = lds + wave * 5120;
+    LAS unsigned char* vl = lds + wave * 10240;
     for (int bu = blockIdx.x; bu < 512; bu += gridDim.x) {
         const int tile = bu >> 4, h = bu & 15;
         const int tc0 = tile * 256, seq0 = (tc0 / S) * S, T = tc0 - seq0;
@@ -457,23 +524,28 @@
         __syncthreads();
         stage_window(Ps + 1024, Ps + 2048, IN_A, S, T - 64, lds, tid);
         __syncthreads();
-        float m[2], l[2]; f32x4 o[2][4];
+        float m[2], l[2]; f32x4 o[2][4]; int t0[2], tq[2], row0[2];
 #pragma unroll
         for (int it = 0; it < 2; ++it) {
-            const int res = wave + 8 * it, tq = T + res + 16 * (lane & 15);
+            const int res = wave + 8 * it; t0[it] = T + res; tq[it] = t0[it] + 16 * (lane & 15); row0[it] = res;
             m[it] = -1e30f; l[it] = 0.f;
 #pragma unroll
             for (int n = 0; n < 4; ++n) o[it][n] = (f32x4){0.f, 0.f, 0.f, 0.f};
-            group_pass_lds<64, 16, 12>(Ps, IN_A, S, tq, slope, lds + WIN_K + res * KROW, lds + WIN_V + res * VROW, lane, m[it], l[it], o[it]);
-        }
+        }
+#ifndef NO_A_G0
+        { const bf16_t* const Pq[2] = {Ps, Ps}; const float sl[2] = {slope, slope};
+          group_pass_lds<64, 16, 12, 2, false>(Pq, IN_A, S, tq, sl, lds, row0, t0, lane, m, l, o); }
+#endif
         __syncthreads();
-#pragma unroll
-        for (int it = 0; it < 2; ++it) {
-            const int res = wave + 8 * it, t0 = T + res, tq = t0 + 16 * (lane & 15);
-            group_pass<4, 64, 4, 6>(Ps + 3072, Ps + 4096, Ps + 5120, IN_A, S, t0, tq, slope * 4.f, vl, lane, m[it], l[it], o[it]);
-            group_pass<16, 64, 1, 5>(Ps + 6144, Ps + 7168, Ps + 8192, IN_A, S, t0, tq, slope * 16.f, vl, lane, m[it], l[it], o[it]);
-            attn_store(Ps + 9216, IN_A, tq, A + (size_t)seq0 * 1024 + h * 64, lane, l[it], o[it]);
-        }
+        asm volatile("" : "+v"(lane));
+#pragma unroll
+        for (int it = 0; it < 2; ++it) tq[it] = t0[it] + 16 * (lane & 15);
+#ifndef NO_A_GL
+        group_pass<4, 64, 4, 6, 2>(Ps + 3072, Ps + 4096, Ps + 5120, IN_A, S, t0, tq, slope * 4.f, vl, lane, m, l, o);
+        group_pass<16, 64, 1, 5, 2>(Ps + 6144, Ps + 7168, Ps + 8192, IN_A, S, t0, tq, slope * 16.f, vl, lane, m, l, o);
+#endif
+#pragma unroll
+        for (int it = 0; it < 2; ++it) attn_store(Ps + 9216, IN_A, tq[it], A + (size_t)seq0 * 1024 + h * 64, lane, l[it], o[it]);
     }
 }
 __device__ __forceinline__ void attn_b_phase(const bf16_t* P, bf16_t* A, int S, const float* sink, LAS unsigned char* lds, int wave, int lane_in, int tid_in) {
@@ -486,14 +558,17 @@
         stage_window(Ps + 1024 + kvh * 64, Ps + 1280 + kvh * 64, IN_B, S, T - 128, lds, tid);
         __syncthreads();
 #pragma unroll 1
-        for (int it = 0; it < 4; ++it) {
-            const int h = kvh * 4 + it, sub = wave, t0 = T + 16 * sub, tq = t0 + (lane & 15);
-            const float slope = __builtin_amdgcn_exp2f(-0.5f * (float)(h + 1)) * LOG2E;
-            float m = sink[h] * LOG2E, l = (lane < 16) ? 1.f : 0.f; f32x4 o[4];
-#pragma unroll
-            for (int n = 0; n < 4; ++n) o[n] = (f32x4){0.f, 0.f, 0.f, 0.f};
-            group_pass_lds<128, 1, 9>(Ps + h * 64, IN_B, S, tq, slope, lds + WIN_K + 16 * sub * KROW, lds + WIN_V + 16 * sub * VROW, lane, m, l, o);
-            attn_store(Ps + 1536 + h * 64, IN_B, tq, A + (size_t)seq0 * 1024 + h * 64, lane, l, o);
+        for (int it = 0; it < 2; ++it) {
+            const int h0 = kvh * 4 + 2 * it, sub = wave, tqv = T + 16 * sub + (lane & 15);
+            float m[2], l[2], sl[2]; f32x4 o[2][4]; const int tq[2] = {tqv, tqv}; const int row0[2] = {16 * sub, 16 * sub};
+            const bf16_t* const Pq[2] = {Ps + h0 * 64, Ps + (h0 + 1) * 64};
+#pragma unroll
+            for (int x = 0; x < 2; ++x) { sl[x] = __builtin_amdgcn_exp2f(-0.5f * (float)(h0 + x + 1)) * LOG2E; m[x] = sink[h0 + x] * LOG2E; l[x] = (lane < 16) ? 1.f : 0.f;
+#pragma unroll
+                for (int n = 0; n < 4; ++n) o[x][n] = (f32x4){0.f, 0.f, 0.f, 0.f}; }
+            { const int tb[2] = {T + 16 * sub, T + 16 * sub}; group_pass_lds<128, 1, 9, 2, true>(Pq, IN_B, S, tq, sl, lds, row0, tb, lane, m, l, o); }
+#pragma unroll
+            for (int x = 0; x < 2; ++x) attn_store(Ps + 1536 + (h0 + x) * 64, IN_B, tqv, A + (size_t)seq0 * 1024 + (h0 + x) * 64, lane, l[x], o[x]);
         }
     }
 }
@@ -522,14 +597,16 @@
     extern __shared__ __attribute__((aligned(16))) unsigned char lds_raw[];
     LAS unsigned char* lds = (LAS unsigned char*)lds_raw;
     cg::grid_group grid = cg::this_grid();
-    const int tid = threadIdx.x, lane = tid & 63, wave = __builtin_amdgcn_readfirstlane(tid >> 6);
+    const int wave = __builtin_amdgcn_readfirstlane((int)threadIdx.x >> 6);
+#define lane0 hw_lane()
+#define tid0 (wave * 64 + hw_lane())
     const int G = gridDim.x, gw = blockIdx.x * NWAVES + wave, NGW = G * NWAVES;
     unsigned char* ws = a.ws;
     float* mod = (float*)(ws + WS_MOD);
     bf16_t* WinA = (bf16_t*)(ws + WS_WINA); bf16_t* WoutA = (bf16_t*)(ws + WS_WOUTA); bf16_t* WinB = (bf16_t*)(ws + WS_WINB); bf16_t* WoutB = (bf16_t*)(ws + WS_WOUTB);
     bf16_t* U = (bf16_t*)(ws + WS_U); bf16_t* ATT = (bf16_t*)(ws + WS_ATT); bf16_t* PROJ = (bf16_t*)(ws + WS_PROJ);
     volatile LAS unsigned* bst = (volatile LAS unsigned*)(lds + 131072 + 64);
-    if (tid < 2) bst[tid] = 0u;
+    if (threadIdx.x < 2) bst[threadIdx.x] = 0u;
     __syncthreads();
     XcdBarrier bar; bar.bar = (unsigned*)(ws + WS_BAR); bar.x = 0; bar.st = bst;
     if (a.ph_hi - a.ph_lo > 1) bar = xcd_barrier_post((unsigned*)(ws + WS_BAR), bst);
@@ -538,6 +615,7 @@
 #define SEAM() do { if (a.ph_lo <= pc && pc + 1 < a.ph_hi) { if (pc == 0) grid.sync(); else xcd_barrier(bar); } ++pc; } while (0)
 
     if (RUN()) {
+        int lane = lane0, tid = tid0; asm volatile("" : "+v"(lane), "+v"(tid));
         LAS float* scr = (LAS float*)(lds + wave * 16384);
         constexpr int I_INA = 16 * (IN_A / 32), I_OUT = 16 * 32, I_INB = 16 * (IN_B / 32);
         constexpr int NITEMS = 2 * I_INA + 2 * I_OUT + 2 * I_INB + 2 * I_OUT;
@@ -573,6 +651,7 @@
     SEAM();
 
     if (RUN()) {
+        int lane = lane0; asm volatile("" : "+v"(lane));
         for (int row = gw; row < NTOK; row += NGW) {
             const int b = batch_of_row(row);
             const float* xr = row < NPROMPT ? a.x_prompt + (size_t)row * DM : a.x_sample + (size_t)(row - NPROMPT) * DM;
@@ -597,17 +676,21 @@
         for (int c = 0; c < nch; ++c) {
             if (RUN()) {
                 pg8::Gemm g{U + (size_t)c * chrows * DM, Win, chrows, ncols, DM}; pg8::StaticOrder S; S.init(chrows, ncols, G, (int)blockIdx.x);
-                pg8::EpiBf16<0> E{PROJ, ncols, nullptr, 0, 0, 1.f};
+                pg8::EpiBf16<0> E{PROJ, ncols, nullptr, 0, 0, CSCALE, isA ? 1 : 2};
 #ifndef NO_GEMM_IN
-                pg8::gemm_phase<pg8::EpiBf16<0>, pg8::StaticOrder, true, true>(lds, g, S, E);
+                pg8::gemm_phase<pg8::EpiBf16<0>, pg8::StaticOrder, true, true>(lds, g, S, E, wave);
 #endif
             }
             SEAM();
             if (RUN()) {
                 const int row0 = c * chrows; const int S_ = row0 < NPROMPT ? 8192 : 4096;
 #ifndef NO_ATT
-                if (isA) attn_a_phase(PROJ, ATT + (size_t)row0 * DM, S_, lds, wave, lane, tid);
-                else attn_b_phase(PROJ, ATT + (size_t)row0 * DM, S_, a.sink_b + li * 16, lds, wave, lane, tid);
+#ifndef NO_ATT_A
+                if (isA) attn_a_phase(PROJ, ATT + (size_t)row0 * DM, S_, lds, wave, lane0, tid0);
+#endif
+#ifndef NO_ATT_B
+                if (!isA) attn_b_phase(PROJ, ATT + (size_t)row0 * DM, S_, a.sink_b + li * 16, lds, wave, lane0, tid0);
+#endif
 #endif
             }
             SEAM();
@@ -616,11 +699,12 @@
             pg8::Gemm g{ATT, Wout, NTOK, DM, DM}; pg8::StaticOrder S; S.init(NTOK, DM, G, (int)blockIdx.x);
             pg8::EpiRes E{l == 0 ? a.x_prompt : a.out, l == 0 ? a.x_sample : a.out + (size_t)NPROMPT * DM, a.out, mod + (size_t)l * NB * 3072 + 2048, 1.681792830507429f};
 #ifndef NO_GEMM_OUT
-            pg8::gemm_phase<pg8::EpiRes, pg8::StaticOrder, true, true>(lds, g, S, E);
+            pg8::gemm_phase<pg8::EpiRes, pg8::StaticOrder, true, true>(lds, g, S, E, wave);
 #endif
         }
         SEAM();
         if (RUN()) {
+            int lane = lane0; asm volatile("" : "+v"(lane));
             const float* gam = a.ln_g + l * DM; const float* bet = a.ln_b + l * DM;
             for (int row = gw; row < NTOK; row += NGW) {
                 float* xr = a.out + (size_t)row * DM;
```

New measurement: 7.291 ms. -2.3%, faster.
